# Performance work log

Measured on AMD Instinct MI355X. Metric: run time of the kernel, lower is better.

## Reference

```python
"""One layer of a hybrid diffusion / flow-matching backbone over latent tokens.

Inputs:
  x      (BATCH, SEQ, D_MODEL)      noisy latent tokens (flattened grid, row = t // GRID_W, col = t % GRID_W)
  c      (BATCH, D_MODEL)           per-sample conditioning vector (timestep + pooled condition)
  ctx    (BATCH, CTX_LEN, D_MODEL)  context tokens (un-noised prefix, no grid / no position)
  c_ctx  (D_MODEL,)                 learned constant modulation vector for context tokens
  + per-layer weights stacked along a leading DEPTH axis.
Output:
  (BATCH, SEQ, D_MODEL) latent stream after DEPTH layers.

Each layer: sandwich-RMSNorm + adaLN mixing sub-layer in which differential attention and
bidirectional gated linear attention (GLA) run in parallel from one combined input projection,
each branch is projected to D_MODEL, merged by per-channel sigmoid gates, then one output
projection; followed by a sandwich-RMSNorm + adaLN squared-ReLU MLP.
"""
import math
import jax, jax.numpy as jnp
from jax import lax
import numpy as np

D_MODEL = 1024
BATCH = 8
SEQ = 8192
DEPTH = 1

GRID_W = 64
CTX_LEN = 256
DA_HEADS = 8
DA_DH = 64
DA_DV = 2 * DA_DH
Q_BLOCK = 128
GLA_HEADS = 4
GLA_DK = D_MODEL // (2 * GLA_HEADS)
GLA_DV = D_MODEL // GLA_HEADS
GLA_GATE_RANK = 16
GLA_GATE_NORM = 16.0
GLA_CHUNK = 64
D_FF = 4 * D_MODEL
ROPE_THETA = 10000.0
ROPE_AXIS_DIM = DA_DH // 2
N_BRANCH = 2
N_MOD = 6
EPS = 1e-6
IN_WIDTHS = (DA_HEADS * 2 * DA_DH,
             DA_HEADS * 2 * DA_DH,
             DA_HEADS * DA_DV,
             GLA_HEADS * GLA_DK,
             GLA_HEADS * GLA_DK,
             GLA_HEADS * GLA_DV,
             2 * GLA_GATE_RANK,
             GLA_HEADS * GLA_DV,
             N_BRANCH * D_MODEL)
D_IN = sum(IN_WIDTHS)


def rms_norm(x, gain):
    xf = x.astype(jnp.float32)
    y = xf * lax.rsqrt(jnp.mean(xf * xf, axis=-1, keepdims=True) + EPS)
    return (y * gain.astype(jnp.float32)).astype(x.dtype)


def modulate(x, shift, scale):
    return x * (1.0 + scale) + shift


def axial_angles(T):
    rows = T // GRID_W
    r, col = jnp.meshgrid(jnp.arange(rows), jnp.arange(GRID_W), indexing='ij')
    inv = ROPE_THETA ** (-jnp.arange(0, ROPE_AXIS_DIM, 2, dtype=jnp.float32) / ROPE_AXIS_DIM)
    ang_r = r.reshape(-1, 1).astype(jnp.float32) * inv
    ang_c = col.reshape(-1, 1).astype(jnp.float32) * inv
    return ang_r, ang_c


def rotate_half_pairs(x, ang):
    cos = jnp.cos(ang)[:, None, None, :].astype(x.dtype)
    sin = jnp.sin(ang)[:, None, None, :].astype(x.dtype)
    x1, x2 = jnp.split(x, 2, axis=-1)
    return jnp.concatenate([x1 * cos - x2 * sin, x2 * cos + x1 * sin], axis=-1)


def axial_rope(x, ang_r, ang_c):
    return jnp.concatenate([rotate_half_pairs(x[..., :ROPE_AXIS_DIM], ang_r),
                            rotate_half_pairs(x[..., ROPE_AXIS_DIM:], ang_c)], axis=-1)


def diff_attend(q, k, v, lam):
    B, Tq = q.shape[:2]
    nblk = Tq // Q_BLOCK
    qb = q.reshape(B, nblk, Q_BLOCK, DA_HEADS, 2, DA_DH).swapaxes(0, 1)
    scale = DA_DH ** -0.5

    def block(qi):
        s = jnp.einsum('bqhcd,bkhcd->bhcqk', qi, k).astype(jnp.float32) * scale
        p = jax.nn.softmax(s, axis=-1)
        p = p[:, :, 0] - lam * p[:, :, 1]
        return jnp.einsum('bhqk,bkhe->bqhe', p.astype(v.dtype), v)

    o = lax.map(block, qb)
    return o.swapaxes(0, 1).reshape(B, Tq, DA_HEADS, DA_DV)


def gla_chunk_scan(q, k, v, g, state):
    B, H, T, _ = q.shape
    dv = v.shape[-1]
    n = T // GLA_CHUNK

    def chunks(a):
        return jnp.moveaxis(a.astype(jnp.float32).reshape(B, H, n, GLA_CHUNK, a.shape[-1]), 2, 0)

    tri = jnp.tril(jnp.ones((GLA_CHUNK, GLA_CHUNK), dtype=bool))[:, :, None]

    def step(S, inp):
        qc, kc, vc, gc = inp
        b = jnp.cumsum(gc, axis=2)
        o_inter = jnp.einsum('bhik,bhkv->bhiv', qc * jnp.exp(b), S)
        diff = b[:, :, :, None, :] - b[:, :, None, :, :]
        decay = jnp.where(tri, jnp.exp(jnp.where(tri, diff, 0.0)), 0.0)
        A = jnp.einsum('bhik,bhjk,bhijk->bhij', qc, kc, decay)
        o_intra = jnp.einsum('bhij,bhjv->bhiv', A, vc)
        b_last = b[:, :, -1:]
        S = jnp.exp(b_last)[:, :, 0, :, None] * S + jnp.einsum(
            'bhjk,bhjv->bhkv', kc * jnp.exp(b_last - b), vc)
        return S, o_inter + o_intra

    S, o = lax.scan(step, state.astype(jnp.float32), (chunks(q), chunks(k), chunks(v), chunks(g)))
    return jnp.moveaxis(o, 0, 2).reshape(B, H, T, dv), S


def gla_final_state(k, v, g):
    b = jnp.cumsum(g.astype(jnp.float32), axis=2)
    w = jnp.exp(b[:, :, -1:] - b)
    return jnp.einsum('bhtk,bhtv->bhkv', k.astype(jnp.float32) * w, v.astype(jnp.float32))


def flip_t(a):
    return jnp.flip(a, axis=2)


def gla_bidir(q, k, v, g_f, g_b, S_f, S_b):
    o_f, _ = gla_chunk_scan(q, k, v, g_f, S_f)
    o_b, _ = gla_chunk_scan(flip_t(q), flip_t(k), flip_t(v), flip_t(g_b), S_b)
    return o_f + flip_t(o_b)


def project(h, w_in, w_gate_up, b_gate_up):
    B, T = h.shape[:2]
    parts = jnp.split(h @ w_in, np.cumsum(IN_WIDTHS)[:-1].tolist(), axis=-1)
    da_q, da_k, da_v, gq, gk, gv, g_low, g_out, merge = parts
    da_q = da_q.reshape(B, T, DA_HEADS, 2, DA_DH)
    da_k = da_k.reshape(B, T, DA_HEADS, 2, DA_DH)
    da_v = da_v.reshape(B, T, DA_HEADS, DA_DV)

    def heads(a, d):
        return a.reshape(B, T, GLA_HEADS, d).transpose(0, 2, 1, 3)

    gq = heads(gq, GLA_DK) * (GLA_DK ** -0.5)
    gk = heads(gk, GLA_DK)
    gv = heads(gv, GLA_DV)
    gate = jnp.einsum('btzr,zrk->btzk', g_low.reshape(B, T, 2, GLA_GATE_RANK), w_gate_up) + b_gate_up
    gate = jax.nn.log_sigmoid(gate.astype(jnp.float32)) / GLA_GATE_NORM
    g_f = heads(gate[:, :, 0], GLA_DK)
    g_b = heads(gate[:, :, 1], GLA_DK)
    return da_q, da_k, da_v, gq, gk, gv, g_f, g_b, g_out, merge


def finish_and_merge(o_da, o_gla, g_out, merge, p, lam_init):
    B, T = o_da.shape[:2]
    y_da = (rms_norm(o_da, p['da_head_norm']) * (1.0 - lam_init)).reshape(B, T, DA_HEADS * DA_DV)
    o_gla = jnp.swapaxes(o_gla, 1, 2).astype(g_out.dtype)
    y_gla = (rms_norm(o_gla, p['gla_head_norm'])
             * jax.nn.silu(g_out.reshape(B, T, GLA_HEADS, GLA_DV))).reshape(B, T, GLA_HEADS * GLA_DV)
    gates = jax.nn.sigmoid(merge).reshape(B, T, N_BRANCH, D_MODEL)
    y = gates[:, :, 0] * (y_da @ p['w_branch_da']) + gates[:, :, 1] * (y_gla @ p['w_branch_gla'])
    return y @ p['w_out']


def sq_relu_mlp(h, w_ff1, w_ff2):
    return jnp.square(jax.nn.relu(h @ w_ff1)) @ w_ff2


def trunk_layer(x, ctx, mod_lat, mod_ctx, p, layer_idx, update_ctx):
    T = x.shape[1]
    lam_init = 0.8 - 0.6 * math.exp(-0.3 * layer_idx)
    f32 = jnp.float32
    lam = (jnp.exp(jnp.sum(p['lambda_q1'].astype(f32) * p['lambda_k1'].astype(f32)))
           - jnp.exp(jnp.sum(p['lambda_q2'].astype(f32) * p['lambda_k2'].astype(f32))) + lam_init)
    sh1, sc1, gt1, sh2, sc2, gt2 = jnp.split(mod_lat, N_MOD, axis=-1)
    csh1, csc1, cgt1, csh2, csc2, cgt2 = jnp.split(mod_ctx, N_MOD, axis=-1)

    h = modulate(rms_norm(x, p['pre_norm1']), sh1, sc1)
    hc = modulate(rms_norm(ctx, p['pre_norm1']), csh1, csc1)
    da_q, da_k, da_v, gq, gk, gv, g_f, g_b, g_out, merge = project(h, p['w_in'], p['w_gate_up'], p['b_gate_up'])
    cda_q, cda_k, cda_v, cgq, cgk, cgv, cg_f, cg_b, cg_out, cmerge = project(hc, p['w_in'], p['w_gate_up'], p['b_gate_up'])

    ang_r, ang_c = axial_angles(T)
    q_lat = axial_rope(da_q, ang_r, ang_c)
    k_lat = axial_rope(da_k, ang_r, ang_c)
    k_all = jnp.concatenate([k_lat, cda_k], axis=1)
    v_all = jnp.concatenate([da_v, cda_v], axis=1)
    o_da = diff_attend(q_lat, k_all, v_all, lam)

    S_f = gla_final_state(cgk, cgv, cg_f)
    S_b = gla_final_state(flip_t(cgk), flip_t(cgv), flip_t(cg_b))
    o_gla = gla_bidir(gq, gk, gv, g_f, g_b, S_f, S_b)

    y = finish_and_merge(o_da, o_gla, g_out, merge, p, lam_init)
    x_new = x + gt1 * rms_norm(y, p['post_norm1'])

    h2 = modulate(rms_norm(x_new, p['pre_norm2']), sh2, sc2)
    x_new = x_new + gt2 * rms_norm(sq_relu_mlp(h2, p['w_ff1'], p['w_ff2']), p['post_norm2'])

    if update_ctx:
        o_da_c = diff_attend(cda_q, cda_k, cda_v, lam)
        zero_state = jnp.zeros_like(S_f)
        o_gla_c = gla_bidir(cgq, cgk, cgv, cg_f, cg_b, zero_state, zero_state)
        yc = finish_and_merge(o_da_c, o_gla_c, cg_out, cmerge, p, lam_init)
        ctx = ctx + cgt1 * rms_norm(yc, p['post_norm1'])
        hc2 = modulate(rms_norm(ctx, p['pre_norm2']), csh2, csc2)
        ctx = ctx + cgt2 * rms_norm(sq_relu_mlp(hc2, p['w_ff1'], p['w_ff2']), p['post_norm2'])
    return x_new, ctx


def setup_inputs(seed: int = 0) -> dict:
    key = jax.random.key(seed)
    ks = jax.random.split(key, 26)
    D = D_MODEL
    nrm = jax.random.normal
    f32 = jnp.float32

    def gain(k, d):
        return 1.0 + 0.05 * nrm(k, (DEPTH, d), f32)

    return {
        'x': nrm(ks[0], (BATCH, SEQ, D), f32),
        'c': nrm(ks[1], (BATCH, D), f32),
        'ctx': nrm(ks[2], (BATCH, CTX_LEN, D), f32),
        'c_ctx': nrm(ks[3], (D,), f32),
        'w_mod': nrm(ks[4], (DEPTH, D, N_MOD * D), f32) * (0.5 * D ** -0.5),
        'b_mod': 0.01 * nrm(ks[5], (DEPTH, N_MOD * D), f32),
        'pre_norm1': gain(ks[6], D),
        'w_in': nrm(ks[7], (DEPTH, D, D_IN), f32) * D ** -0.5,
        'w_gate_up': nrm(ks[8], (DEPTH, 2, GLA_GATE_RANK, GLA_HEADS * GLA_DK), f32) * GLA_GATE_RANK ** -0.5,
        'b_gate_up': 0.1 * nrm(ks[9], (DEPTH, 2, GLA_HEADS * GLA_DK), f32),
        'lambda_q1': 0.1 * nrm(ks[10], (DEPTH, DA_DH), f32),
        'lambda_k1': 0.1 * nrm(ks[11], (DEPTH, DA_DH), f32),
        'lambda_q2': 0.1 * nrm(ks[12], (DEPTH, DA_DH), f32),
        'lambda_k2': 0.1 * nrm(ks[13], (DEPTH, DA_DH), f32),
        'da_head_norm': gain(ks[14], DA_DV),
        'gla_head_norm': gain(ks[15], GLA_DV),
        'w_branch_da': nrm(ks[16], (DEPTH, DA_HEADS * DA_DV, D), f32) * (DA_HEADS * DA_DV) ** -0.5,
        'w_branch_gla': nrm(ks[17], (DEPTH, GLA_HEADS * GLA_DV, D), f32) * (GLA_HEADS * GLA_DV) ** -0.5,
        'w_out': nrm(ks[18], (DEPTH, D, D), f32) * D ** -0.5,
        'post_norm1': gain(ks[19], D),
        'pre_norm2': gain(ks[20], D),
        'w_ff1': nrm(ks[21], (DEPTH, D, D_FF), f32) * D ** -0.5,
        'w_ff2': nrm(ks[22], (DEPTH, D_FF, D), f32) * D_FF ** -0.5,
        'post_norm2': gain(ks[23], D),
    }


def reference(x, c, ctx, c_ctx, w_mod, b_mod, pre_norm1, w_in, w_gate_up, b_gate_up,
              lambda_q1, lambda_k1, lambda_q2, lambda_k2, da_head_norm, gla_head_norm,
              w_branch_da, w_branch_gla, w_out, post_norm1, pre_norm2, w_ff1, w_ff2, post_norm2):
    for layer in range(DEPTH):
        mod_lat = (jax.nn.silu(c) @ w_mod[layer] + b_mod[layer])[:, None, :]
        mod_ctx = (jax.nn.silu(c_ctx) @ w_mod[layer] + b_mod[layer])[None, None, :]
        p = {
            'pre_norm1': pre_norm1[layer], 'w_in': w_in[layer],
            'w_gate_up': w_gate_up[layer], 'b_gate_up': b_gate_up[layer],
            'lambda_q1': lambda_q1[layer], 'lambda_k1': lambda_k1[layer],
            'lambda_q2': lambda_q2[layer], 'lambda_k2': lambda_k2[layer],
            'da_head_norm': da_head_norm[layer], 'gla_head_norm': gla_head_norm[layer],
            'w_branch_da': w_branch_da[layer], 'w_branch_gla': w_branch_gla[layer],
            'w_out': w_out[layer], 'post_norm1': post_norm1[layer],
            'pre_norm2': pre_norm2[layer], 'w_ff1': w_ff1[layer], 'w_ff2': w_ff2[layer],
            'post_norm2': post_norm2[layer],
        }
        x, ctx = trunk_layer(x, ctx, mod_lat, mod_ctx, p, layer, layer + 1 < DEPTH)
    return x
```

## Files before the change

### kernel.hip

```cpp
#include <hip/hip_runtime.h>
#include <hip/hip_cooperative_groups.h>
#include <cstdio>
namespace cg = cooperative_groups;

typedef unsigned short bf16_t;
typedef short bf16x8 __attribute__((ext_vector_type(8)));
typedef float f32x16 __attribute__((ext_vector_type(16)));
typedef float f32x4 __attribute__((ext_vector_type(4)));
typedef float f32x2 __attribute__((ext_vector_type(2)));
typedef __bf16 bf2_t __attribute__((ext_vector_type(2)));
typedef _Float16 h4_t __attribute__((ext_vector_type(4)));

#define DI __device__ __forceinline__
#define MFMA32(a, b, c) __builtin_amdgcn_mfma_f32_32x32x16_bf16((a), (b), (c), 0, 0, 0)

constexpr int NT = 512;
constexpr int TLAT = 8192, NB = 8, NLAT = 65536, NROW = 67584, TKV = 8448;
constexpr float EPS = 1e-6f;
constexpr size_t MiB = 1048576;
constexpr size_t OFF_WIN = 0;
constexpr size_t OFF_WDA = OFF_WIN + 8448ull * 1024 * 2;
constexpr size_t OFF_WGLA = OFF_WDA + 2 * MiB;
constexpr size_t OFF_WOUT = OFF_WGLA + 2 * MiB;
constexpr size_t OFF_WFF1 = OFF_WOUT + 2 * MiB;
constexpr size_t OFF_WFF2 = OFF_WFF1 + 8 * MiB;
constexpr size_t OFF_MODP = OFF_WFF2 + 8 * MiB;
constexpr size_t OFF_ROPE = OFF_MODP + 16ull * 9 * 6144 * 4;
constexpr size_t OFF_GLOW = OFF_ROPE + 16384;
constexpr size_t R_H = 64 * MiB;
constexpr size_t R_Q = R_H + 132 * MiB;
constexpr size_t R_K = R_Q + 128 * MiB;
constexpr size_t R_VT = R_K + 132 * MiB;
constexpr size_t R_GQ = R_VT + 132 * MiB;
constexpr size_t R_GK = R_GQ + 64 * MiB;
constexpr size_t R_GVT = R_GK + 66 * MiB;
constexpr size_t R_SG = R_GVT + 132 * MiB;
constexpr size_t WS_END = R_SG + 128 * MiB;
static_assert(OFF_GLOW + 67584ull * 32 * 4 <= R_H, "small region overflow");
static_assert(WS_END <= 1024 * MiB, "workspace overflow");
constexpr size_t R_BF = R_Q;
constexpr size_t R_BB = R_Q + 66 * MiB;
constexpr size_t R_OF = R_K + 4 * MiB;
constexpr size_t R_OB = R_VT;
constexpr size_t R_YGLA = R_GQ;
constexpr size_t R_Y = R_GVT;
constexpr size_t R_Y2 = R_SG;
constexpr size_t R_H2 = R_H;
constexpr size_t R_U = R_Q;
constexpr size_t R_Y3 = R_GVT;

struct Params {
    const float *x, *c, *ctx, *c_ctx, *w_mod, *b_mod, *pre_norm1, *w_in, *w_gate_up, *b_gate_up;
    const float *lq1, *lk1, *lq2, *lk2, *da_hn, *gla_hn, *w_bda, *w_bgla, *w_out, *post_norm1, *pre_norm2, *w_ff1, *w_ff2, *post_norm2;
    float* out;
    char* ws;
};

DI unsigned pk2(float a, float b) { f32x2 v = {a, b}; bf2_t r = __builtin_convertvector(v, bf2_t); return __builtin_bit_cast(unsigned, r); }
DI bf16_t bf1(float a) { __bf16 r = (__bf16)a; return __builtin_bit_cast(unsigned short, r); }
DI float bflo(unsigned v) { return __uint_as_float(v << 16); }
DI float bfhi(unsigned v) { return __uint_as_float(v & 0xffff0000u); }
DI float wave_sum(float v) {
#pragma unroll
    for (int o = 32; o >= 1; o >>= 1) v += __shfl_xor(v, o);
    return v;
}
DI int get_tid() { int t = threadIdx.x; asm volatile("" : "+v"(t)); return t; }
DI float sigmoidf_(float x) { return 1.0f / (1.0f + __expf(-x)); }

template <int MODE>
DI void repack(const float* __restrict__ src, int K, int Nsrc, bf16_t* __restrict__ dst, int Nd, long gtid, long gsz) {
    const long total = (long)Nd * (K / 8);
    for (long it = gtid; it < total; it += gsz) {
        const int n = (int)(it % Nd), kc = (int)(it / Nd);
        int col = n; bool valid = true;
        if (MODE == 1) { if (n < 5120) col = n; else if (n < 8192) col = n + 32; else if (n < 8224) col = n - 8192 + 5120; else valid = false; }
        float v[8];
#pragma unroll
        for (int j = 0; j < 8; ++j) v[j] = valid ? src[(size_t)(kc * 8 + j) * Nsrc + col] : 0.f;
        uint4 o; o.x = pk2(v[0], v[1]); o.y = pk2(v[2], v[3]); o.z = pk2(v[4], v[5]); o.w = pk2(v[6], v[7]);
        *(uint4*)(dst + (size_t)n * K + kc * 8) = o;
    }
}

DI void sincos_acc(float a, float& s, float& c) {
    const float q = rintf(a * 0.63661977236758134f);
    float r = fmaf(-q, 1.5703125f, a); r = fmaf(-q, 4.837512969970703125e-4f, r); r = fmaf(-q, 7.54978995489188216e-8f, r);
    const float r2 = r * r;
    const float sp = r + r * r2 * (-1.6666666666e-1f + r2 * (8.3333333333e-3f + r2 * (-1.98412698e-4f + r2 * 2.7557319e-6f)));
    const float cp = 1.0f + r2 * (-0.5f + r2 * (4.16666666667e-2f + r2 * (-1.38888888889e-3f + r2 * (2.48015873e-5f + r2 * -2.75573192e-7f))));
    const int qi = ((int)q) & 3;
    s = (qi == 0) ? sp : (qi == 1) ? cp : (qi == 2) ? -sp : -cp;
    c = (qi == 0) ? cp : (qi == 1) ? -sp : (qi == 2) ? -cp : sp;
}

DI void phase_prep(const Params& p, char* smem) {
    const int tid = get_tid();
    const long gsz = (long)gridDim.x * NT, gtid = (long)blockIdx.x * NT + tid;
    char* ws = p.ws;
    repack<1>(p.w_in, 1024, 8224, (bf16_t*)(ws + OFF_WIN), 8448, gtid, gsz);
    repack<0>(p.w_bda, 1024, 1024, (bf16_t*)(ws + OFF_WDA), 1024, gtid, gsz);
    repack<0>(p.w_bgla, 1024, 1024, (bf16_t*)(ws + OFF_WGLA), 1024, gtid, gsz);
    repack<0>(p.w_out, 1024, 1024, (bf16_t*)(ws + OFF_WOUT), 1024, gtid, gsz);
    repack<0>(p.w_ff1, 1024, 4096, (bf16_t*)(ws + OFF_WFF1), 4096, gtid, gsz);
    repack<0>(p.w_ff2, 4096, 1024, (bf16_t*)(ws + OFF_WFF2), 1024, gtid, gsz);
    if (gtid < 2048) {
        const int pos = (int)gtid >> 4, f = (int)gtid & 15;
        const float inv = exp2f(-(float)f * (13.287712379549449f / 16.0f));
        float s, c; sincos_acc((float)pos * inv, s, c);
        float* rt = (float*)(ws + OFF_ROPE);
        rt[gtid] = c; rt[2048 + gtid] = s;
    }
    float* sil = (float*)smem;
    float* modp = (float*)(ws + OFF_MODP);
    for (int item = blockIdx.x; item < 192; item += gridDim.x) {
        const int cb = item % 12, ks = item / 12;
        __syncthreads();
        for (int i = tid; i < 9 * 64; i += NT) {
            const int r = i >> 6, kk = i & 63;
            const float v = (r < 8) ? p.c[r * 1024 + ks * 64 + kk] : p.c_ctx[ks * 64 + kk];
            sil[i] = v * sigmoidf_(v);
        }
        __syncthreads();
        const int n = cb * 512 + tid;
        float acc[9];
#pragma unroll
        for (int r = 0; r < 9; ++r) acc[r] = 0.f;
        for (int kk = 0; kk < 64; ++kk) {
            const float w = p.w_mod[(size_t)(ks * 64 + kk) * 6144 + n];
#pragma unroll
            for (int r = 0; r < 9; ++r) acc[r] = fmaf(sil[r * 64 + kk], w, acc[r]);
        }
#pragma unroll
        for (int r = 0; r < 9; ++r) modp[(size_t)(ks * 9 + r) * 6144 + n] = acc[r];
    }
}

DI void load_mod(const Params& p, int r, int which, float* dst) {
    const float* modp = (const float*)(p.ws + OFF_MODP);
    for (int n = threadIdx.x; n < 1024; n += NT) {
        float a = p.b_mod[which * 1024 + n];
#pragma unroll
        for (int ks = 0; ks < 16; ++ks) a += modp[(size_t)(ks * 9 + r) * 6144 + which * 1024 + n];
        dst[n] = a;
    }
}

DI void phase_h(const Params& p, char* smem) {
    float* md = (float*)smem;
    const int tid = get_tid(), lane = tid & 63, w = tid >> 6;
    bf16_t* H = (bf16_t*)(p.ws + R_H);
    for (int tile = blockIdx.x; tile < 264; tile += gridDim.x) {
        const int r = tile < 256 ? (tile >> 5) : 8;
        __syncthreads();
        load_mod(p, r, 0, md); load_mod(p, r, 1, md + 1024);
        __syncthreads();
        for (int i = 0; i < 32; ++i) {
            const int row = tile * 256 + w * 32 + i;
            const float* src = row < NLAT ? p.x + (size_t)row * 1024 : p.ctx + (size_t)(row - NLAT) * 1024;
            f32x4 v[4]; float ss = 0.f;
#pragma unroll
            for (int j = 0; j < 4; ++j) { v[j] = *(const f32x4*)(src + lane * 4 + 256 * j); ss += v[j].x * v[j].x + v[j].y * v[j].y + v[j].z * v[j].z + v[j].w * v[j].w; }
            ss = wave_sum(ss);
            const float rs = rsqrtf(ss * (1.0f / 1024.0f) + EPS);
#pragma unroll
            for (int j = 0; j < 4; ++j) {
                const int col = lane * 4 + 256 * j;
                const f32x4 g = *(const f32x4*)(p.pre_norm1 + col);
                const f32x4 sh = *(const f32x4*)(md + col), sc = *(const f32x4*)(md + 1024 + col);
                const float o0 = v[j].x * rs * g.x * (1.f + sc.x) + sh.x, o1 = v[j].y * rs * g.y * (1.f + sc.y) + sh.y;
                const float o2 = v[j].z * rs * g.z * (1.f + sc.z) + sh.z, o3 = v[j].w * rs * g.w * (1.f + sc.w) + sh.w;
                uint2 o; o.x = pk2(o0, o1); o.y = pk2(o2, o3);
                *(uint2*)(H + (size_t)row * 1024 + col) = o;
            }
        }
    }
}

typedef __attribute__((address_space(3))) unsigned lds_u32;
DI lds_u32* to_lds(const void* p) { return (lds_u32*)(unsigned)(size_t)p; }
#define GLDS16(src, dst) __builtin_amdgcn_global_load_lds((const unsigned*)(src), to_lds(dst), 16, 0, 0)

template <class Epi>
DI void gemm_tile(const bf16_t* A, int lda, const bf16_t* B, int ldb, int K, int m0, int n0, char* smem, Epi& epi) {
    const int tid = get_tid(), lane = tid & 63, w = tid >> 6, wm = w >> 2, wn = w & 3, l31 = lane & 31, hh = lane >> 5;
    f32x16 acc[4][2];
#pragma unroll
    for (int i = 0; i < 4; ++i)
#pragma unroll
        for (int j = 0; j < 2; ++j)
#pragma unroll
            for (int e = 0; e < 16; ++e) acc[i][j][e] = 0.f;
    const int srow = 8 * w + (lane >> 3), schunk = (lane & 7) ^ (4 * (w & 1) + (lane >> 4));
    const bf16_t* ga = A + (size_t)(m0 + srow) * lda + schunk * 8;
    const bf16_t* gb = B + (size_t)(n0 + srow) * ldb + schunk * 8;
    const int sw = (l31 >> 1) & 7;
    const int aofs = (128 * wm + l31) * 128, bofs = 32768 + (64 * wn + l31) * 128;
    char* sdst = smem + w * 1024;
#define GEMM_STAGE(buf, kt_) do { _Pragma("unroll") for (int i = 0; i < 4; ++i) { \
        GLDS16(ga + (size_t)i * 64 * lda + (kt_) * 64, sdst + (buf) * 65536 + i * 8192); \
        GLDS16(gb + (size_t)i * 64 * ldb + (kt_) * 64, sdst + (buf) * 65536 + 32768 + i * 8192); } } while (0)
    GEMM_STAGE(0, 0);
    asm volatile("s_waitcnt vmcnt(0)" ::: "memory");
    __syncthreads();
    const int KT = K >> 6;
    for (int kt = 0; kt < KT; ++kt) {
        const int cur = kt & 1;
        if (kt + 1 < KT) GEMM_STAGE(cur ^ 1, kt + 1);
        const char* sb = smem + cur * 65536;
#pragma unroll
        for (int ks = 0; ks < 4; ++ks) {
            const int co = ((2 * ks + hh) ^ sw) << 4;
            bf16x8 af[4], bf[2];
#pragma unroll
            for (int mi = 0; mi < 4; ++mi) af[mi] = *(const bf16x8*)(sb + aofs + mi * 4096 + co);
#pragma unroll
            for (int ni = 0; ni < 2; ++ni) bf[ni] = *(const bf16x8*)(sb + bofs + ni * 4096 + co);
#pragma unroll
            for (int mi = 0; mi < 4; ++mi)
#pragma unroll
                for (int ni = 0; ni < 2; ++ni) acc[mi][ni] = MFMA32(bf[ni], af[mi], acc[mi][ni]);
        }
        asm volatile("s_waitcnt vmcnt(0)" ::: "memory");
        __syncthreads();
    }
#undef GEMM_STAGE
#pragma unroll
    for (int mi = 0; mi < 4; ++mi)
#pragma unroll
        for (int ni = 0; ni < 2; ++ni) { epi(m0 + 128 * wm + 32 * mi + l31, n0 + 64 * wn + 32 * ni, acc[mi][ni], hh); asm volatile("" ::: "memory"); }
}

DI void tile_map(int id, int MT, int NTl, int& mt, int& nt) {
    const int x = id & 7, local = id >> 3, mtx = MT >> 3;
    const int full = mtx >> 2, per = 4 * NTl;
    int patch = local / per, wv = local - patch * per, pm = 4;
    if (patch >= full) { patch = full; wv = local - full * per; pm = mtx - full * 4; }
    const int mo = wv % pm; nt = wv / pm;
    mt = (patch * 4 + mo) * 8 + x;
}

template <class Epi>
DI void gemm_phase(const bf16_t* A, int lda, const bf16_t* B, int ldb, int K, int MT, int NTl, char* smem, Epi& epi) {
    const int total = MT * NTl;
    for (int id = blockIdx.x; id < total; id += gridDim.x) {
        int mt, nt; tile_map(id, MT, NTl, mt, nt);
        gemm_tile(A, lda, B, ldb, K, mt * 256, nt * 256, smem, epi);
    }
}

struct EpiIn {
    bf16_t *Q, *Kk, *Vt, *gq, *gk, *gvT, *sg, *mg; float* glow; const float* rope;
    DI void operator()(int row, int cb, const f32x16& v, int hh) const {
        if (cb >= 8224) return;
        const bool lat = row < NLAT;
        int b, t;
        if (lat) { b = row >> 13; t = row & 8191; } else { const int r2 = row - NLAT; b = r2 >> 8; t = TLAT + (r2 & 255); }
        if (cb < 2048) {
            const bool isq = cb < 1024;
            if (isq && !lat) return;
            const int c = cb & 1023, head = c >> 7, comp = (c >> 6) & 1, half = (c >> 5) & 1;
            float o[16];
            if (lat) {
                const int pos = half ? (t & 63) : (t >> 6);
                const float* cs = rope + pos * 16; const float* sn = rope + 2048 + pos * 16;
#pragma unroll
                for (int g = 0; g < 2; ++g) {
                    const f32x4 c4 = *(const f32x4*)(cs + 8 * g + 4 * hh), s4 = *(const f32x4*)(sn + 8 * g + 4 * hh);
#pragma unroll
                    for (int j = 0; j < 4; ++j) {
                        const float x1 = v[4 * g + j], x2 = v[4 * (g + 2) + j];
                        o[4 * g + j] = x1 * c4[j] - x2 * s4[j];
                        o[4 * (g + 2) + j] = x2 * c4[j] + x1 * s4[j];
                    }
                }
            } else {
#pragma unroll
                for (int e = 0; e < 16; ++e) o[e] = v[e];
            }
            const float scl = isq ? 0.125f * 1.4426950408889634f : 1.0f;
            bf16_t* dst = isq ? Q + ((size_t)((b * 8 + head) * 2 + comp) * TLAT + t) * 64 : Kk + ((size_t)((b * 8 + head) * 2 + comp) * TKV + t) * 64;
#pragma unroll
            for (int g = 0; g < 4; ++g) {
                uint2 u; u.x = pk2(o[4 * g] * scl, o[4 * g + 1] * scl); u.y = pk2(o[4 * g + 2] * scl, o[4 * g + 3] * scl);
                *(uint2*)(dst + 32 * half + 8 * g + 4 * hh) = u;
            }
        } else if (cb < 3072) {
            const int c = cb - 2048, head = c >> 7, dv0 = c & 127;
            bf16_t* dst = Vt + (size_t)((b * 8 + head) * 128 + dv0) * TKV + t;
#pragma unroll
            for (int e = 0; e < 16; ++e) dst[(size_t)(8 * (e >> 2) + 4 * hh + (e & 3)) * TKV] = bf1(v[e]);
        } else if (cb < 4096) {
            const bool isq = cb < 3584;
            if (isq && !lat) return;
            const int c = (cb - 3072) & 511;
            const float scl = isq ? 0.08838834764831845f : 1.0f;
            bf16_t* dst = (isq ? gq : gk) + (size_t)row * 512 + c;
#pragma unroll
            for (int g = 0; g < 4; ++g) {
                uint2 u; u.x = pk2(v[4 * g] * scl, v[4 * g + 1] * scl); u.y = pk2(v[4 * g + 2] * scl, v[4 * g + 3] * scl);
                *(uint2*)(dst + 8 * g + 4 * hh) = u;
            }
        } else if (cb < 5120) {
            const int c = cb - 4096, head = c >> 8, dv0 = c & 255;
            bf16_t* dst = gvT + (size_t)((b * 4 + head) * 256 + dv0) * TKV + t;
#pragma unroll
            for (int e = 0; e < 16; ++e) dst[(size_t)(8 * (e >> 2) + 4 * hh + (e & 3)) * TKV] = bf1(v[e]);
        } else if (cb < 6144) {
            if (!lat) return;
            bf16_t* dst = sg + (size_t)row * 1024 + (cb - 5120);
#pragma unroll
            for (int g = 0; g < 4; ++g) {
                float s[4];
#pragma unroll
                for (int j = 0; j < 4; ++j) { const float xx = v[4 * g + j]; s[j] = xx * sigmoidf_(xx); }
                uint2 u; u.x = pk2(s[0], s[1]); u.y = pk2(s[2], s[3]);
                *(uint2*)(dst + 8 * g + 4 * hh) = u;
            }
        } else if (cb < 8192) {
            if (!lat) return;
            bf16_t* dst = mg + (size_t)row * 2048 + (cb - 6144);
#pragma unroll
            for (int g = 0; g < 4; ++g) {
                uint2 u; u.x = pk2(sigmoidf_(v[4 * g]), sigmoidf_(v[4 * g + 1])); u.y = pk2(sigmoidf_(v[4 * g + 2]), sigmoidf_(v[4 * g + 3]));
                *(uint2*)(dst + 8 * g + 4 * hh) = u;
            }
        } else {
            float* dst = glow + (size_t)row * 32;
#pragma unroll
            for (int g = 0; g < 4; ++g) { f32x4 u = {v[4 * g], v[4 * g + 1], v[4 * g + 2], v[4 * g + 3]}; *(f32x4*)(dst + 8 * g + 4 * hh) = u; }
        }
    }
};

struct EpiGate0 {
    bf16_t* Y; const bf16_t* mg;
    DI void operator()(int row, int cb, const f32x16& v, int hh) const {
#pragma unroll
        for (int g = 0; g < 4; ++g) {
            const int col = cb + 8 * g + 4 * hh;
            const uint2 m = *(const uint2*)(mg + (size_t)row * 2048 + col);
            uint2 u; u.x = pk2(v[4 * g] * bflo(m.x), v[4 * g + 1] * bfhi(m.x)); u.y = pk2(v[4 * g + 2] * bflo(m.y), v[4 * g + 3] * bfhi(m.y));
            *(uint2*)(Y + (size_t)row * 1024 + col) = u;
        }
    }
};
struct EpiGate1 {
    bf16_t* Y; const bf16_t* mg;
    DI void operator()(int row, int cb, const f32x16& v, int hh) const {
#pragma unroll
        for (int g = 0; g < 4; ++g) {
            const int col = cb + 8 * g + 4 * hh;
            const uint2 m = *(const uint2*)(mg + (size_t)row * 2048 + 1024 + col);
            const uint2 pr = *(const uint2*)(Y + (size_t)row * 1024 + col);
            uint2 u; u.x = pk2(bflo(pr.x) + v[4 * g] * bflo(m.x), bfhi(pr.x) + v[4 * g + 1] * bfhi(m.x));
            u.y = pk2(bflo(pr.y) + v[4 * g + 2] * bflo(m.y), bfhi(pr.y) + v[4 * g + 3] * bfhi(m.y));
            *(uint2*)(Y + (size_t)row * 1024 + col) = u;
        }
    }
};
template <int ACT>
struct EpiStore {
    bf16_t* O; int ldo;
    DI void operator()(int row, int cb, const f32x16& v, int hh) const {
#pragma unroll
        for (int g = 0; g < 4; ++g) {
            float s[4];
#pragma unroll
            for (int j = 0; j < 4; ++j) { float xx = v[4 * g + j]; if (ACT == 1) { xx = fmaxf(xx, 0.f); xx = xx * xx; } s[j] = xx; }
            uint2 u; u.x = pk2(s[0], s[1]); u.y = pk2(s[2], s[3]);
            *(uint2*)(O + (size_t)row * ldo + cb + 8 * g + 4 * hh) = u;
        }
    }
};

DI int kappa(int r) { return (r & ~12) | ((r & 4) << 1) | ((r & 8) >> 1); }

DI float xhalf_max(float v) {
    typedef unsigned u32x2 __attribute__((ext_vector_type(2)));
    const unsigned u = __float_as_uint(v);
    const u32x2 r = __builtin_amdgcn_permlane32_swap(u, u, false, false);
    return fmaxf(__uint_as_float(r[0]), __uint_as_float(r[1]));
}
DI float xhalf_sum(float v) {
    typedef unsigned u32x2 __attribute__((ext_vector_type(2)));
    const unsigned u = __float_as_uint(v);
    const u32x2 r = __builtin_amdgcn_permlane32_swap(u, u, false, false);
    return __uint_as_float(r[0]) + __uint_as_float(r[1]);
}
DI float max16(const f32x16& s) {
    const float a = fmaxf(fmaxf(fmaxf(s[0], s[1]), fmaxf(s[2], s[3])), fmaxf(fmaxf(s[4], s[5]), fmaxf(s[6], s[7])));
    const float b = fmaxf(fmaxf(fmaxf(s[8], s[9]), fmaxf(s[10], s[11])), fmaxf(fmaxf(s[12], s[13]), fmaxf(s[14], s[15])));
    return fmaxf(a, b);
}

DI void phase_attn(const Params& p, char* smem) {
    const int tid = get_tid(), lane = tid & 63, w = tid >> 6, l31 = lane & 31, hh = lane >> 5;
    const int g = w >> 1, comp = w & 1;
    const bf16_t* Q = (const bf16_t*)(p.ws + R_Q);
    const bf16_t* Kk = (const bf16_t*)(p.ws + R_K);
    const bf16_t* Vt = (const bf16_t*)(p.ws + R_VT);
    bf16_t* YDA = (bf16_t*)(p.ws + R_H);
    float d1 = 0.f, d2 = 0.f;
    for (int i = 0; i < 64; ++i) { d1 += p.lq1[i] * p.lk1[i]; d2 += p.lq2[i] * p.lk2[i]; }
    const float lam = __expf(d1) - __expf(d2) + 0.2f;
    const int krs = 8 * w + (lane >> 3), kcs = (lane & 7) ^ (4 * (w & 1) + (lane >> 4));
    const int vrs = 4 * w + (lane >> 4), vcs = (lane & 15) ^ ((4 * w + (lane >> 4)) & 15);
    const int krow = kappa(l31);
    const int ksw = (krow >> 1) & 7, vsw = l31 & 15;
    float* xbuf = (float*)smem + g * 4096;
    char* sdst = smem + w * 1024;
    for (int id = blockIdx.x; id < 4096; id += gridDim.x) {
        const int x = id & 7, j = id >> 3, bh = (j >> 6) * 8 + x, qt = j & 63;
        const int b = bh >> 3, h = bh & 7;
        const bf16_t* qp = Q + ((size_t)(bh * 2 + comp) * TLAT + qt * 128 + g * 32 + l31) * 64 + hh * 8;
        bf16x8 qf[4];
#pragma unroll
        for (int ks = 0; ks < 4; ++ks) qf[ks] = *(const bf16x8*)(qp + ks * 16);
        const bf16_t* gk0 = Kk + ((size_t)(bh * 2 + 0) * TKV + krs) * 64 + kcs * 8;
        const bf16_t* gk1 = gk0 + (size_t)TKV * 64;
        const bf16_t* gv = Vt + ((size_t)bh * 128 + vrs) * TKV + vcs * 8;
#define ATT_STAGE(buf, kt_) do { _Pragma("unroll") for (int jj = 0; jj < 2; ++jj) { \
            GLDS16(gk0 + (size_t)((kt_) * 128 + 64 * jj) * 64, sdst + (buf) * 65536 + jj * 8192); \
            GLDS16(gk1 + (size_t)((kt_) * 128 + 64 * jj) * 64, sdst + (buf) * 65536 + 16384 + jj * 8192); } \
            _Pragma("unroll") for (int jj = 0; jj < 4; ++jj) GLDS16(gv + (size_t)(32 * jj) * TKV + (kt_) * 128, sdst + (buf) * 65536 + 32768 + jj * 8192); } while (0)
        f32x16 O[4];
#pragma unroll
        for (int d = 0; d < 4; ++d)
#pragma unroll
            for (int e = 0; e < 16; ++e) O[d][e] = 0.f;
        float m = -INFINITY, l = 0.f;
        __syncthreads();
        ATT_STAGE(0, 0);
        asm volatile("s_waitcnt vmcnt(0)" ::: "memory");
        __syncthreads();
        constexpr int NKT = TKV / 128;
        for (int kt = 0; kt < NKT; ++kt) {
            const int cur = kt & 1;
            if (kt + 1 < NKT) ATT_STAGE(cur ^ 1, kt + 1);
            const char* sb = smem + cur * 65536;
            const char* skc = sb + comp * 16384;
            f32x16 S[4];
#pragma unroll
            for (int sub = 0; sub < 4; ++sub) {
#pragma unroll
                for (int e = 0; e < 16; ++e) S[sub][e] = 0.f;
#pragma unroll
                for (int ks = 0; ks < 4; ++ks) {
                    const bf16x8 kf = *(const bf16x8*)(skc + (32 * sub + krow) * 128 + (((2 * ks + hh) ^ ksw) << 4));
                    S[sub] = MFMA32(kf, qf[ks], S[sub]);
                }
            }
            float mt = fmaxf(fmaxf(max16(S[0]), max16(S[1])), fmaxf(max16(S[2]), max16(S[3])));
            mt = xhalf_max(mt);
            if (__any(mt > m + 8.0f)) {
                const float mn = fmaxf(m, mt);
                const float al = __builtin_amdgcn_exp2f(m - mn);
                l *= al;
#pragma unroll
                for (int d = 0; d < 4; ++d)
#pragma unroll
                    for (int e = 0; e < 16; ++e) O[d][e] *= al;
                m = mn;
            }
#pragma unroll
            for (int sub = 0; sub < 4; ++sub) {
                float pv[16];
#pragma unroll
                for (int e = 0; e < 16; ++e) { pv[e] = __builtin_amdgcn_exp2f(S[sub][e] - m); l += pv[e]; }
                typedef unsigned u32x4 __attribute__((ext_vector_type(4)));
                const u32x4 ua = {pk2(pv[0], pv[1]), pk2(pv[2], pv[3]), pk2(pv[4], pv[5]), pk2(pv[6], pv[7])};
                const u32x4 ub = {pk2(pv[8], pv[9]), pk2(pv[10], pv[11]), pk2(pv[12], pv[13]), pk2(pv[14], pv[15])};
                const bf16x8 pb0 = __builtin_bit_cast(bf16x8, ua), pb1 = __builtin_bit_cast(bf16x8, ub);
#pragma unroll
                for (int dt = 0; dt < 4; ++dt) {
                    const char* vr = sb + 32768 + (32 * dt + l31) * 256;
                    const bf16x8 v0 = *(const bf16x8*)(vr + (((4 * sub + hh) ^ vsw) << 4));
                    const bf16x8 v1 = *(const bf16x8*)(vr + (((4 * sub + 2 + hh) ^ vsw) << 4));
                    O[dt] = MFMA32(v0, pb0, O[dt]);
                    O[dt] = MFMA32(v1, pb1, O[dt]);
                }
            }
            asm volatile("s_waitcnt vmcnt(0)" ::: "memory");
            __syncthreads();
        }
#undef ATT_STAGE
        l = xhalf_sum(l);
        if (comp == 1) {
            const float i1 = lam / l;
#pragma unroll
            for (int d = 0; d < 4; ++d)
#pragma unroll
                for (int e = 0; e < 16; ++e) xbuf[(d * 16 + e) * 64 + lane] = O[d][e] * i1;
        }
        __syncthreads();
        if (comp == 0) {
            const float i0 = 1.0f / l;
            float ss = 0.f;
#pragma unroll
            for (int d = 0; d < 4; ++d)
#pragma unroll
                for (int e = 0; e < 16; ++e) { const float o = O[d][e] * i0 - xbuf[(d * 16 + e) * 64 + lane]; O[d][e] = o; ss += o * o; }
            ss = xhalf_sum(ss);
            const float rs = rsqrtf(ss * (1.0f / 128.0f) + EPS) * 0.8f;
            const int t = qt * 128 + g * 32 + l31;
            bf16_t* dst = YDA + ((size_t)b * TLAT + t) * 1024 + h * 128;
#pragma unroll
            for (int d = 0; d < 4; ++d)
#pragma unroll
                for (int gg = 0; gg < 4; ++gg) {
                    const int dv = 32 * d + 8 * gg + 4 * hh;
                    const f32x4 hn = *(const f32x4*)(p.da_hn + dv);
                    uint2 u; u.x = pk2(O[d][4 * gg] * rs * hn.x, O[d][4 * gg + 1] * rs * hn.y); u.y = pk2(O[d][4 * gg + 2] * rs * hn.z, O[d][4 * gg + 3] * rs * hn.w);
                    *(uint2*)(dst + dv) = u;
                }
        }
    }
}

DI void phase_gate(const Params& p, char* smem) {
    const int tid = get_tid();
    const float* glow = (const float*)(p.ws + OFF_GLOW);
    float* sg = (float*)smem;
    float wf[16], wb[16];
#pragma unroll
    for (int r = 0; r < 16; ++r) { wf[r] = p.w_gate_up[(size_t)r * 512 + tid]; wb[r] = p.w_gate_up[(size_t)(16 + r) * 512 + tid]; }
    const float biasf = p.b_gate_up[tid], biasb = p.b_gate_up[512 + tid];
    _Float16* BF = (_Float16*)(p.ws + R_BF);
    _Float16* BB = (_Float16*)(p.ws + R_BB);
    for (int ch = blockIdx.x; ch < 1056; ch += gridDim.x) {
        __syncthreads();
        *(f32x4*)(sg + tid * 4) = *(const f32x4*)(glow + (size_t)ch * 2048 + tid * 4);
        __syncthreads();
        float run = 0.f;
#pragma unroll 4
        for (int i = 0; i < 64; ++i) {
            const float* gl = sg + i * 32;
            float a = biasf;
#pragma unroll
            for (int r = 0; r < 16; ++r) a = fmaf(gl[r], wf[r], a);
            const float ls = fminf(a, 0.f) - __logf(1.0f + __expf(-fabsf(a)));
            run += ls * (1.0f / 16.0f);
            BF[(size_t)(ch * 64 + i) * 512 + tid] = (_Float16)run;
        }
        run = 0.f;
#pragma unroll 4
        for (int i = 63; i >= 0; --i) {
            const float* gl = sg + i * 32 + 16;
            float a = biasb;
#pragma unroll
            for (int r = 0; r < 16; ++r) a = fmaf(gl[r], wb[r], a);
            const float ls = fminf(a, 0.f) - __logf(1.0f + __expf(-fabsf(a)));
            run += ls * (1.0f / 16.0f);
            BB[(size_t)(ch * 64 + i) * 512 + tid] = (_Float16)run;
        }
    }
}

struct GlaRegs { uint2 k[2][2], q[2][2], bb[2][2], bl[2][2]; uint4 v[4]; };

DI void phase_gla(const Params& p, char* smem) {
    if (blockIdx.x >= 64) return;
    const int tid = get_tid(), lane = tid & 63, w = tid >> 6, l31 = lane & 31, hh = lane >> 5;
    const int unit = blockIdx.x, dir = unit & 1, bh = unit >> 1, b = bh >> 2, h = bh & 3;
    const bf16_t* gq = (const bf16_t*)(p.ws + R_GQ);
    const bf16_t* gk = (const bf16_t*)(p.ws + R_GK);
    const bf16_t* gvT = (const bf16_t*)(p.ws + R_GVT) + (size_t)bh * 256 * TKV;
    const _Float16* B16 = (const _Float16*)(p.ws + (dir ? R_BB : R_BF));
    bf16_t* Oo = (bf16_t*)(p.ws + (dir ? R_OB : R_OF));
    char* sQt = smem;
    char* sKt = smem + 16384;
    char* sKh = smem + 32768;
    char* sVT = smem + 49152;
    char* sA = smem + 81920;
    float* sD = (float*)(smem + 90112);
    f32x16 S[4];
#pragma unroll
    for (int k = 0; k < 4; ++k)
#pragma unroll
        for (int e = 0; e < 16; ++e) S[k][e] = 0.f;
    const int sw = (l31 >> 1) & 7;
    GlaRegs R;
    auto chunk_info = [&](int step, int& rowbase, int& tcol, bool& emit) {
        if (step < 4) { const int cc = dir ? 3 - step : step; rowbase = NLAT + b * 256 + cc * 64; tcol = TLAT + cc * 64; emit = false; }
        else { const int cc = dir ? 127 - (step - 4) : step - 4; rowbase = b * TLAT + cc * 64; tcol = cc * 64; emit = true; }
    };
    auto load_chunk = [&](int step) {
        int rowbase, tcol; bool emit; chunk_info(step, rowbase, tcol, emit);
        const int rl = rowbase + (dir ? 0 : 63);
#pragma unroll
        for (int i = 0; i < 2; ++i) {
            const int item = tid + NT * i, tok = item >> 4, c = item & 15, d0 = 16 * (c >> 1) + 4 * (c & 1);
            const size_t ro = (size_t)(rowbase + tok) * 512 + h * 128 + d0;
            R.k[i][0] = *(const uint2*)(gk + ro); R.k[i][1] = *(const uint2*)(gk + ro + 8);
            if (emit) { R.q[i][0] = *(const uint2*)(gq + ro); R.q[i][1] = *(const uint2*)(gq + ro + 8); }
            else { R.q[i][0] = make_uint2(0, 0); R.q[i][1] = make_uint2(0, 0); }
            R.bb[i][0] = *(const uint2*)(B16 + ro); R.bb[i][1] = *(const uint2*)(B16 + ro + 8);
            const size_t rlo = (size_t)rl * 512 + h * 128 + d0;
            R.bl[i][0] = *(const uint2*)(B16 + rlo); R.bl[i][1] = *(const uint2*)(B16 + rlo + 8);
        }
#pragma unroll
        for (int i = 0; i < 4; ++i) R.v[i] = *(const uint4*)(gvT + (size_t)((tid >> 3) + 64 * i) * TKV + tcol + (tid & 7) * 8);
    };
    auto stage_chunk = [&]() {
#pragma unroll
        for (int i = 0; i < 2; ++i) {
            const int item = tid + NT * i, tok = item >> 4, c = item & 15, d0 = 16 * (c >> 1) + 4 * (c & 1);
            float qo[8], ko[8];
#pragma unroll
            for (int g = 0; g < 2; ++g) {
                const h4_t bv = __builtin_bit_cast(h4_t, R.bb[i][g]), lv = __builtin_bit_cast(h4_t, R.bl[i][g]);
                const float kk[4] = {bflo(R.k[i][g].x), bfhi(R.k[i][g].x), bflo(R.k[i][g].y), bfhi(R.k[i][g].y)};
                const float qq[4] = {bflo(R.q[i][g].x), bfhi(R.q[i][g].x), bflo(R.q[i][g].y), bfhi(R.q[i][g].y)};
#pragma unroll
                for (int j = 0; j < 4; ++j) {
                    const float bb = (float)bv[j], bl = (float)lv[j];
                    qo[4 * g + j] = qq[j] * __expf(bb);
                    ko[4 * g + j] = kk[j] * __expf(-bb);
                    const float kh = kk[j] * __expf(bl - bb);
                    const int dk = d0 + 8 * g + j;
                    *(bf16_t*)(sKh + dk * 128 + ((((tok >> 3) ^ ((dk >> 1) & 7))) << 4) + (tok & 7) * 2) = bf1(kh);
                    if (tok == 0) sD[dk] = __expf(bl);
                }
            }
            const int po = tok * 256 + ((c ^ (tok & 15)) << 4);
            uint4 uq, uk;
            uq.x = pk2(qo[0], qo[1]); uq.y = pk2(qo[2], qo[3]); uq.z = pk2(qo[4], qo[5]); uq.w = pk2(qo[6], qo[7]);
            uk.x = pk2(ko[0], ko[1]); uk.y = pk2(ko[2], ko[3]); uk.z = pk2(ko[4], ko[5]); uk.w = pk2(ko[6], ko[7]);
            *(uint4*)(sQt + po) = uq; *(uint4*)(sKt + po) = uk;
        }
#pragma unroll
        for (int i = 0; i < 4; ++i) {
            const int row = (tid >> 3) + 64 * i, scn = tid & 7;
            *(uint4*)(sVT + row * 128 + ((scn ^ ((row >> 1) & 7)) << 4)) = R.v[i];
        }
    };
    load_chunk(0);
    for (int step = 0; step < 132; ++step) {
        int rowbase, tcol; bool emit; chunk_info(step, rowbase, tcol, emit);
        stage_chunk();
        __syncthreads();
        if (step + 1 < 132) load_chunk(step + 1);
        const int dvb = 32 * w;
        if (emit) {
            if (w < 4) {
                const int ti = w >> 1, tj = w & 1;
                f32x16 a;
#pragma unroll
                for (int e = 0; e < 16; ++e) a[e] = 0.f;
                const bool dead = dir ? (tj < ti) : (tj > ti);
                if (!dead) {
#pragma unroll
                    for (int ks = 0; ks < 8; ++ks) {
                        const int ri = 32 * ti + l31, rj = 32 * tj + l31, c = 2 * ks + hh;
                        const bf16x8 af = *(const bf16x8*)(sQt + ri * 256 + ((c ^ (ri & 15)) << 4));
                        const bf16x8 bf = *(const bf16x8*)(sKt + rj * 256 + ((c ^ (rj & 15)) << 4));
                        a = MFMA32(af, bf, a);
                    }
                }
                const int jj = 32 * tj + l31;
#pragma unroll
                for (int e = 0; e < 16; ++e) {
                    const int ii = 32 * ti + (e & 3) + 8 * (e >> 2) + 4 * hh;
                    const bool keep = dir ? (jj >= ii) : (jj <= ii);
                    *(bf16_t*)(sA + ii * 128 + ((((jj >> 3) ^ ((ii >> 1) & 7))) << 4) + (jj & 7) * 2) = bf1(keep ? a[e] : 0.f);
                }
            }
            f32x16 o[2];
#pragma unroll
            for (int mt = 0; mt < 2; ++mt)
#pragma unroll
                for (int e = 0; e < 16; ++e) o[mt][e] = 0.f;
#pragma unroll
            for (int kt = 0; kt < 4; ++kt)
#pragma unroll
                for (int s = 0; s < 2; ++s) {
                    typedef unsigned u32x4 __attribute__((ext_vector_type(4)));
                    u32x4 pu = {pk2(S[kt][8 * s], S[kt][8 * s + 1]), pk2(S[kt][8 * s + 2], S[kt][8 * s + 3]), pk2(S[kt][8 * s + 4], S[kt][8 * s + 5]), pk2(S[kt][8 * s + 6], S[kt][8 * s + 7])};
                    const bf16x8 sf = __builtin_bit_cast(bf16x8, pu);
#pragma unroll
                    for (int mt = 0; mt < 2; ++mt) {
                        const int ri = 32 * mt + l31, c = 4 * kt + 2 * s + hh;
                        const bf16x8 af = *(const bf16x8*)(sQt + ri * 256 + ((c ^ (ri & 15)) << 4));
                        o[mt] = MFMA32(af, sf, o[mt]);
                    }
                }
            __syncthreads();
#pragma unroll
            for (int s2 = 0; s2 < 4; ++s2) {
                const int c = 2 * s2 + hh;
                const bf16x8 vf = *(const bf16x8*)(sVT + (dvb + l31) * 128 + ((c ^ sw) << 4));
#pragma unroll
                for (int mt = 0; mt < 2; ++mt) {
                    const bf16x8 af = *(const bf16x8*)(sA + (32 * mt + l31) * 128 + ((c ^ sw) << 4));
                    o[mt] = MFMA32(af, vf, o[mt]);
                }
            }
            bf16_t* od = Oo + (size_t)rowbase * 1024 + h * 256 + dvb + l31;
#pragma unroll
            for (int mt = 0; mt < 2; ++mt)
#pragma unroll
                for (int e = 0; e < 16; ++e) od[(size_t)(32 * mt + (e & 3) + 8 * (e >> 2) + 4 * hh) * 1024] = bf1(o[mt][e]);
        }
#pragma unroll
        for (int kt = 0; kt < 4; ++kt)
#pragma unroll
            for (int e = 0; e < 16; ++e) S[kt][e] *= sD[32 * kt + (e & 3) + 8 * (e >> 2) + 4 * hh];
#pragma unroll
        for (int s2 = 0; s2 < 4; ++s2) {
            const int c = 2 * s2 + hh;
            const bf16x8 vf = *(const bf16x8*)(sVT + (dvb + l31) * 128 + ((c ^ sw) << 4));
#pragma unroll
            for (int kt = 0; kt < 4; ++kt) {
                const bf16x8 af = *(const bf16x8*)(sKh + (32 * kt + l31) * 128 + ((c ^ sw) << 4));
                S[kt] = MFMA32(af, vf, S[kt]);
            }
        }
        __syncthreads();
    }
}

DI void phase_combine(const Params& p) {
    const int tid = get_tid(), lane = tid & 63, w = tid >> 6;
    const bf16_t* OF = (const bf16_t*)(p.ws + R_OF);
    const bf16_t* OB = (const bf16_t*)(p.ws + R_OB);
    const bf16_t* SG = (const bf16_t*)(p.ws + R_SG);
    bf16_t* Y = (bf16_t*)(p.ws + R_YGLA);
    for (int row = blockIdx.x * 8 + w; row < NLAT; row += gridDim.x * 8) {
        const size_t o = (size_t)row * 1024 + lane * 16;
        const uint4 a0 = *(const uint4*)(OF + o), a1 = *(const uint4*)(OF + o + 8);
        const uint4 b0 = *(const uint4*)(OB + o), b1 = *(const uint4*)(OB + o + 8);
        const uint4 g0 = *(const uint4*)(SG + o), g1 = *(const uint4*)(SG + o + 8);
        const unsigned au[8] = {a0.x, a0.y, a0.z, a0.w, a1.x, a1.y, a1.z, a1.w};
        const unsigned bu[8] = {b0.x, b0.y, b0.z, b0.w, b1.x, b1.y, b1.z, b1.w};
        const unsigned gu[8] = {g0.x, g0.y, g0.z, g0.w, g1.x, g1.y, g1.z, g1.w};
        float v[16]; float ss = 0.f;
#pragma unroll
        for (int e = 0; e < 8; ++e) { v[2 * e] = bflo(au[e]) + bflo(bu[e]); v[2 * e + 1] = bfhi(au[e]) + bfhi(bu[e]); ss += v[2 * e] * v[2 * e] + v[2 * e + 1] * v[2 * e + 1]; }
#pragma unroll
        for (int of = 8; of >= 1; of >>= 1) ss += __shfl_xor(ss, of);
        const float rs = rsqrtf(ss * (1.0f / 256.0f) + EPS);
        const float* gn = p.gla_hn + ((lane * 16) & 255);
        unsigned ou[8];
#pragma unroll
        for (int e = 0; e < 8; ++e) ou[e] = pk2(v[2 * e] * rs * gn[2 * e] * bflo(gu[e]), v[2 * e + 1] * rs * gn[2 * e + 1] * bfhi(gu[e]));
        *(uint4*)(Y + o) = make_uint4(ou[0], ou[1], ou[2], ou[3]);
        *(uint4*)(Y + o + 8) = make_uint4(ou[4], ou[5], ou[6], ou[7]);
    }
}

template <int MODE>
DI void phase_rows(const Params& p, char* smem) {
    float* md = (float*)smem;
    const int tid = get_tid(), lane = tid & 63, w = tid >> 6;
    const bf16_t* Yin = (const bf16_t*)(p.ws + (MODE == 0 ? R_Y2 : R_Y3));
    bf16_t* H2 = (bf16_t*)(p.ws + R_H2);
    const float* pn = MODE == 0 ? p.post_norm1 : p.post_norm2;
    for (int tile = blockIdx.x; tile < 256; tile += gridDim.x) {
        const int r = tile >> 5;
        __syncthreads();
        if (MODE == 0) { load_mod(p, r, 2, md); load_mod(p, r, 3, md + 1024); load_mod(p, r, 4, md + 2048); }
        else load_mod(p, r, 5, md);
        __syncthreads();
        for (int i = 0; i < 32; ++i) {
            const int row = tile * 256 + w * 32 + i;
            float y[16]; float ss = 0.f;
#pragma unroll
            for (int j = 0; j < 4; ++j) {
                const uint2 u = *(const uint2*)(Yin + (size_t)row * 1024 + lane * 4 + 256 * j);
                y[4 * j] = bflo(u.x); y[4 * j + 1] = bfhi(u.x); y[4 * j + 2] = bflo(u.y); y[4 * j + 3] = bfhi(u.y);
                ss += y[4 * j] * y[4 * j] + y[4 * j + 1] * y[4 * j + 1] + y[4 * j + 2] * y[4 * j + 2] + y[4 * j + 3] * y[4 * j + 3];
            }
            ss = wave_sum(ss);
            const float rs = rsqrtf(ss * (1.0f / 1024.0f) + EPS);
            float xn[16]; float s2 = 0.f;
#pragma unroll
            for (int j = 0; j < 4; ++j) {
                const int col = lane * 4 + 256 * j;
                const float* xs = (MODE == 0 ? p.x : (const float*)p.out) + (size_t)row * 1024 + col;
                const f32x4 xv = *(const f32x4*)xs, g = *(const f32x4*)(pn + col), gt = *(const f32x4*)(md + col);
#pragma unroll
                for (int e = 0; e < 4; ++e) { xn[4 * j + e] = xv[e] + gt[e] * (y[4 * j + e] * rs * g[e]); s2 += xn[4 * j + e] * xn[4 * j + e]; }
                f32x4 ov = {xn[4 * j], xn[4 * j + 1], xn[4 * j + 2], xn[4 * j + 3]};
                *(f32x4*)(p.out + (size_t)row * 1024 + col) = ov;
            }
            if (MODE == 0) {
                s2 = wave_sum(s2);
                const float rs2 = rsqrtf(s2 * (1.0f / 1024.0f) + EPS);
#pragma unroll
                for (int j = 0; j < 4; ++j) {
                    const int col = lane * 4 + 256 * j;
                    const f32x4 g = *(const f32x4*)(p.pre_norm2 + col), sh = *(const f32x4*)(md + 1024 + col), sc = *(const f32x4*)(md + 2048 + col);
                    float o[4];
#pragma unroll
                    for (int e = 0; e < 4; ++e) o[e] = xn[4 * j + e] * rs2 * g[e] * (1.f + sc[e]) + sh[e];
                    uint2 u; u.x = pk2(o[0], o[1]); u.y = pk2(o[2], o[3]);
                    *(uint2*)(H2 + (size_t)row * 1024 + col) = u;
                }
            }
        }
    }
}

__global__ void __launch_bounds__(NT) fwd_megakernel(Params p) {
    __shared__ __attribute__((aligned(16))) char smem[131072];
    cg::grid_group grid = cg::this_grid();
    char* ws = p.ws;
    phase_prep(p, smem);
    grid.sync();
    phase_h(p, smem);
    grid.sync();
    {
        EpiIn e; e.Q = (bf16_t*)(ws + R_Q); e.Kk = (bf16_t*)(ws + R_K); e.Vt = (bf16_t*)(ws + R_VT); e.gq = (bf16_t*)(ws + R_GQ); e.gk = (bf16_t*)(ws + R_GK);
        e.gvT = (bf16_t*)(ws + R_GVT); e.sg = (bf16_t*)(ws + R_SG); e.mg = (bf16_t*)p.out; e.glow = (float*)(ws + OFF_GLOW); e.rope = (const float*)(ws + OFF_ROPE);
        gemm_phase((const bf16_t*)(ws + R_H), 1024, (const bf16_t*)(ws + OFF_WIN), 1024, 1024, 264, 33, smem, e);
    }
    grid.sync();
    phase_attn(p, smem);
    grid.sync();
    phase_gate(p, smem);
    grid.sync();
    phase_gla(p, smem);
    grid.sync();
    phase_combine(p);
    grid.sync();
    {
        EpiGate0 e0; e0.Y = (bf16_t*)(ws + R_Y); e0.mg = (const bf16_t*)p.out;
        gemm_phase((const bf16_t*)(ws + R_H), 1024, (const bf16_t*)(ws + OFF_WDA), 1024, 1024, 256, 4, smem, e0);
        EpiGate1 e1; e1.Y = (bf16_t*)(ws + R_Y); e1.mg = (const bf16_t*)p.out;
        gemm_phase((const bf16_t*)(ws + R_YGLA), 1024, (const bf16_t*)(ws + OFF_WGLA), 1024, 1024, 256, 4, smem, e1);
    }
    grid.sync();
    {
        EpiStore<0> e; e.O = (bf16_t*)(ws + R_Y2); e.ldo = 1024;
        gemm_phase((const bf16_t*)(ws + R_Y), 1024, (const bf16_t*)(ws + OFF_WOUT), 1024, 1024, 256, 4, smem, e);
    }
    grid.sync();
    phase_rows<0>(p, smem);
    grid.sync();
    {
        EpiStore<1> e; e.O = (bf16_t*)(ws + R_U); e.ldo = 4096;
        gemm_phase((const bf16_t*)(ws + R_H2), 1024, (const bf16_t*)(ws + OFF_WFF1), 1024, 1024, 256, 16, smem, e);
    }
    grid.sync();
    {
        EpiStore<0> e; e.O = (bf16_t*)(ws + R_Y3); e.ldo = 1024;
        gemm_phase((const bf16_t*)(ws + R_U), 4096, (const bf16_t*)(ws + OFF_WFF2), 4096, 4096, 256, 4, smem, e);
    }
    grid.sync();
    phase_rows<1>(p, smem);
}

extern "C" void kernel_launch(void* const* d_in, const int* in_sizes, int n_in, void* d_out, int out_size, void* d_ws, size_t ws_size, hipStream_t stream) {
    static int grid_blocks = 0;
    if (!grid_blocks) {
        int dev = 0, cus = 0, per_cu = 0;
        hipGetDevice(&dev);
        hipDeviceGetAttribute(&cus, hipDeviceAttributeMultiprocessorCount, dev);
        hipOccupancyMaxActiveBlocksPerMultiprocessor(&per_cu, fwd_megakernel, NT, 0);
        if (per_cu < 1) per_cu = 1;
        grid_blocks = cus * per_cu;
        if (grid_blocks > 256) grid_blocks = 256;
    }
    Params p{};
    const float* const* in = (const float* const*)d_in;
    p.x = in[0]; p.c = in[1]; p.ctx = in[2]; p.c_ctx = in[3]; p.w_mod = in[4]; p.b_mod = in[5]; p.pre_norm1 = in[6]; p.w_in = in[7];
    p.w_gate_up = in[8]; p.b_gate_up = in[9]; p.lq1 = in[10]; p.lk1 = in[11]; p.lq2 = in[12]; p.lk2 = in[13]; p.da_hn = in[14]; p.gla_hn = in[15];
    p.w_bda = in[16]; p.w_bgla = in[17]; p.w_out = in[18]; p.post_norm1 = in[19]; p.pre_norm2 = in[20]; p.w_ff1 = in[21]; p.w_ff2 = in[22]; p.post_norm2 = in[23];
    p.out = (float*)d_out; p.ws = (char*)d_ws;
    void* args[] = {&p};
    hipError_t e = hipLaunchCooperativeKernel((void*)fwd_megakernel, dim3(grid_blocks), dim3(NT), args, 0, stream);
    if (e != hipSuccess) fprintf(stderr, "cooperative launch failed: %s (grid %d)\n", hipGetErrorString(e), grid_blocks);
}
```

Measured before the change: 9.316 ms.

## Add softmax max-bound fast path, cross-tile GEMM prefetch, custom grid barrier, GLA/gate overlap

Several ideas land at once. The K-projection epilogue records a per-head max key norm so attention can bound the logits from Cauchy-Schwarz and skip online-max rescaling when the bound is small. The GEMM prefetches the first K-tile of the block's next output tile, and V/gv outputs are computed with swapped MFMA operands for transposed stores. A lightweight atomic grid barrier replaces cooperative grid.sync, the DA gate GEMM runs on idle blocks during the GLA phase, and the sD scaling loads are vectorized. This adds more complexity and a hand-written barrier, and the fast path depends on the bound check to stay numerically safe.

Measured after the change: 8.662 ms. -7.0%, faster.

```diff
diff --git a/kernel.hip b/kernel.hip
--- a/kernel.hip
+++ b/kernel.hip
@@ -27,6 +27,8 @@
 constexpr size_t OFF_MODP = OFF_WFF2 + 8 * MiB;
 constexpr size_t OFF_ROPE = OFF_MODP + 16ull * 9 * 6144 * 4;
 constexpr size_t OFF_GLOW = OFF_ROPE + 16384;
+constexpr size_t OFF_KMAX = OFF_GLOW + 67584ull * 32 * 4;
+constexpr size_t OFF_BAR = OFF_KMAX + 1024;
 constexpr size_t R_H = 64 * MiB;
 constexpr size_t R_Q = R_H + 132 * MiB;
 constexpr size_t R_K = R_Q + 128 * MiB;
@@ -36,7 +38,7 @@
 constexpr size_t R_GVT = R_GK + 66 * MiB;
 constexpr size_t R_SG = R_GVT + 132 * MiB;
 constexpr size_t WS_END = R_SG + 128 * MiB;
-static_assert(OFF_GLOW + 67584ull * 32 * 4 <= R_H, "small region overflow");
+static_assert(OFF_BAR + 1024 <= R_H, "small region overflow");
 static_assert(WS_END <= 1024 * MiB, "workspace overflow");
 constexpr size_t R_BF = R_Q;
 constexpr size_t R_BB = R_Q + 66 * MiB;
@@ -104,6 +106,7 @@
     repack<0>(p.w_out, 1024, 1024, (bf16_t*)(ws + OFF_WOUT), 1024, gtid, gsz);
     repack<0>(p.w_ff1, 1024, 4096, (bf16_t*)(ws + OFF_WFF1), 4096, gtid, gsz);
     repack<0>(p.w_ff2, 4096, 1024, (bf16_t*)(ws + OFF_WFF2), 1024, gtid, gsz);
+    if (gtid < 256) ((float*)(ws + OFF_KMAX))[gtid] = 0.f;
     if (gtid < 2048) {
         const int pos = (int)gtid >> 4, f = (int)gtid & 15;
         const float inv = exp2f(-(float)f * (13.287712379549449f / 16.0f));
@@ -181,8 +184,8 @@
 DI lds_u32* to_lds(const void* p) { return (lds_u32*)(unsigned)(size_t)p; }
 #define GLDS16(src, dst) __builtin_amdgcn_global_load_lds((const unsigned*)(src), to_lds(dst), 16, 0, 0)
 
-template <class Epi>
-DI void gemm_tile(const bf16_t* A, int lda, const bf16_t* B, int ldb, int K, int m0, int n0, char* smem, Epi& epi) {
+template <bool SWAP, class Epi>
+DI void gemm_tile(const bf16_t* A, int lda, const bf16_t* B, int ldb, int K, int m0, int n0, bool first, bool has_next, int nm0, int nn0, char* smem, Epi& epi) {
     const int tid = get_tid(), lane = tid & 63, w = tid >> 6, wm = w >> 2, wn = w & 3, l31 = lane & 31, hh = lane >> 5;
     f32x16 acc[4][2];
 #pragma unroll
@@ -194,19 +197,24 @@
     const int srow = 8 * w + (lane >> 3), schunk = (lane & 7) ^ (4 * (w & 1) + (lane >> 4));
     const bf16_t* ga = A + (size_t)(m0 + srow) * lda + schunk * 8;
     const bf16_t* gb = B + (size_t)(n0 + srow) * ldb + schunk * 8;
+    const bf16_t* nga = A + (size_t)(nm0 + srow) * lda + schunk * 8;
+    const bf16_t* ngb = B + (size_t)(nn0 + srow) * ldb + schunk * 8;
     const int sw = (l31 >> 1) & 7;
     const int aofs = (128 * wm + l31) * 128, bofs = 32768 + (64 * wn + l31) * 128;
     char* sdst = smem + w * 1024;
-#define GEMM_STAGE(buf, kt_) do { _Pragma("unroll") for (int i = 0; i < 4; ++i) { \
-        GLDS16(ga + (size_t)i * 64 * lda + (kt_) * 64, sdst + (buf) * 65536 + i * 8192); \
-        GLDS16(gb + (size_t)i * 64 * ldb + (kt_) * 64, sdst + (buf) * 65536 + 32768 + i * 8192); } } while (0)
-    GEMM_STAGE(0, 0);
-    asm volatile("s_waitcnt vmcnt(0)" ::: "memory");
-    __syncthreads();
+#define GEMM_STAGE(pa, pb, buf, kt_) do { _Pragma("unroll") for (int i = 0; i < 4; ++i) { \
+        GLDS16(pa + (size_t)i * 64 * lda + (kt_) * 64, sdst + (buf) * 65536 + i * 8192); \
+        GLDS16(pb + (size_t)i * 64 * ldb + (kt_) * 64, sdst + (buf) * 65536 + 32768 + i * 8192); } } while (0)
+    if (first) {
+        GEMM_STAGE(ga, gb, 0, 0);
+        asm volatile("s_waitcnt vmcnt(0)" ::: "memory");
+        __syncthreads();
+    }
     const int KT = K >> 6;
     for (int kt = 0; kt < KT; ++kt) {
         const int cur = kt & 1;
-        if (kt + 1 < KT) GEMM_STAGE(cur ^ 1, kt + 1);
+        if (kt + 1 < KT) GEMM_STAGE(ga, gb, cur ^ 1, kt + 1);
+        else if (has_next) GEMM_STAGE(nga, ngb, cur ^ 1, 0);
         const char* sb = smem + cur * 65536;
 #pragma unroll
         for (int ks = 0; ks < 4; ++ks) {
@@ -219,7 +227,7 @@
 #pragma unroll
             for (int mi = 0; mi < 4; ++mi)
 #pragma unroll
-                for (int ni = 0; ni < 2; ++ni) acc[mi][ni] = MFMA32(bf[ni], af[mi], acc[mi][ni]);
+                for (int ni = 0; ni < 2; ++ni) acc[mi][ni] = SWAP ? MFMA32(af[mi], bf[ni], acc[mi][ni]) : MFMA32(bf[ni], af[mi], acc[mi][ni]);
         }
         asm volatile("s_waitcnt vmcnt(0)" ::: "memory");
         __syncthreads();
@@ -228,7 +236,11 @@
 #pragma unroll
     for (int mi = 0; mi < 4; ++mi)
 #pragma unroll
-        for (int ni = 0; ni < 2; ++ni) { epi(m0 + 128 * wm + 32 * mi + l31, n0 + 64 * wn + 32 * ni, acc[mi][ni], hh); asm volatile("" ::: "memory"); }
+        for (int ni = 0; ni < 2; ++ni) {
+            if constexpr (SWAP) epi.vt(m0 + 128 * wm + 32 * mi + 4 * hh, n0 + 64 * wn + 32 * ni + l31, acc[mi][ni]);
+            else epi(m0 + 128 * wm + 32 * mi + l31, n0 + 64 * wn + 32 * ni, acc[mi][ni], hh);
+            asm volatile("" ::: "memory");
+        }
 }
 
 DI void tile_map(int id, int MT, int NTl, int& mt, int& nt) {
@@ -240,17 +252,48 @@
     mt = (patch * 4 + mo) * 8 + x;
 }
 
+template <bool VSWAP, class Epi>
+DI void gemm_phase_ex(const bf16_t* A, int lda, const bf16_t* B, int ldb, int K, int MT, int NTl, char* smem, Epi& epi, int bid, int nblk) {
+    const int total = MT * NTl;
+    bool first = true;
+    for (int id = bid; id < total; id += nblk) {
+        int mt, nt, mt2 = 0, nt2 = 0; tile_map(id, MT, NTl, mt, nt);
+        const bool has_next = id + nblk < total;
+        if (has_next) tile_map(id + nblk, MT, NTl, mt2, nt2);
+        if constexpr (VSWAP) { if (Epi::is_vt(nt)) { gemm_tile<true>(A, lda, B, ldb, K, mt * 256, nt * 256, first, has_next, mt2 * 256, nt2 * 256, smem, epi); first = false; continue; } }
+        gemm_tile<false>(A, lda, B, ldb, K, mt * 256, nt * 256, first, has_next, mt2 * 256, nt2 * 256, smem, epi);
+        first = false;
+    }
+}
 template <class Epi>
 DI void gemm_phase(const bf16_t* A, int lda, const bf16_t* B, int ldb, int K, int MT, int NTl, char* smem, Epi& epi) {
-    const int total = MT * NTl;
-    for (int id = blockIdx.x; id < total; id += gridDim.x) {
-        int mt, nt; tile_map(id, MT, NTl, mt, nt);
-        gemm_tile(A, lda, B, ldb, K, mt * 256, nt * 256, smem, epi);
-    }
-}
-
+    gemm_phase_ex<false>(A, lda, B, ldb, K, MT, NTl, smem, epi, blockIdx.x, gridDim.x);
+}
+
+DI float xhalf_max(float v) {
+    typedef unsigned u32x2 __attribute__((ext_vector_type(2)));
+    const unsigned u = __float_as_uint(v);
+    const u32x2 r = __builtin_amdgcn_permlane32_swap(u, u, false, false);
+    return fmaxf(__uint_as_float(r[0]), __uint_as_float(r[1]));
+}
+DI float xhalf_sum(float v) {
+    typedef unsigned u32x2 __attribute__((ext_vector_type(2)));
+    const unsigned u = __float_as_uint(v);
+    const u32x2 r = __builtin_amdgcn_permlane32_swap(u, u, false, false);
+    return __uint_as_float(r[0]) + __uint_as_float(r[1]);
+}
 struct EpiIn {
-    bf16_t *Q, *Kk, *Vt, *gq, *gk, *gvT, *sg, *mg; float* glow; const float* rope;
+    bf16_t *Q, *Kk, *Vt, *gq, *gk, *gvT, *sg, *mg; float* glow; const float* rope; float* kmax;
+    static DI bool is_vt(int nt) { return (nt >= 8 && nt < 12) || (nt >= 16 && nt < 20); }
+    DI void vt(int row0, int col, const f32x16& v) const {
+        int b, t;
+        if (row0 < NLAT) { b = row0 >> 13; t = row0 & 8191; } else { const int r2 = row0 - NLAT; b = r2 >> 8; t = TLAT + (r2 & 255); }
+        bf16_t* dst;
+        if (col < 3072) { const int c = col - 2048; dst = Vt + (size_t)((b * 8 + (c >> 7)) * 128 + (c & 127)) * TKV + t; }
+        else { const int c = col - 4096; dst = gvT + (size_t)((b * 4 + (c >> 8)) * 256 + (c & 255)) * TKV + t; }
+#pragma unroll
+        for (int g = 0; g < 4; ++g) { uint2 u; u.x = pk2(v[4 * g], v[4 * g + 1]); u.y = pk2(v[4 * g + 2], v[4 * g + 3]); *(uint2*)(dst + 8 * g) = u; }
+    }
     DI void operator()(int row, int cb, const f32x16& v, int hh) const {
         if (cb >= 8224) return;
         const bool lat = row < NLAT;
@@ -278,6 +321,15 @@
 #pragma unroll
                 for (int e = 0; e < 16; ++e) o[e] = v[e];
             }
+            if (!isq) {
+                float ssq = 0.f;
+#pragma unroll
+                for (int e = 0; e < 16; ++e) ssq += o[e] * o[e];
+                ssq = xhalf_sum(ssq);
+#pragma unroll
+                for (int of = 16; of >= 1; of >>= 1) ssq = fmaxf(ssq, __shfl_xor(ssq, of));
+                if ((threadIdx.x & 63) == 0) atomicMax((unsigned*)(kmax + ((b * 8 + head) * 2 + comp) * 2 + half), __float_as_uint(ssq));
+            }
             const float scl = isq ? 0.125f * 1.4426950408889634f : 1.0f;
             bf16_t* dst = isq ? Q + ((size_t)((b * 8 + head) * 2 + comp) * TLAT + t) * 64 : Kk + ((size_t)((b * 8 + head) * 2 + comp) * TKV + t) * 64;
 #pragma unroll
@@ -334,14 +386,14 @@
 };
 
 struct EpiGate0 {
-    bf16_t* Y; const bf16_t* mg;
+    bf16_t* mg;
     DI void operator()(int row, int cb, const f32x16& v, int hh) const {
 #pragma unroll
         for (int g = 0; g < 4; ++g) {
             const int col = cb + 8 * g + 4 * hh;
             const uint2 m = *(const uint2*)(mg + (size_t)row * 2048 + col);
             uint2 u; u.x = pk2(v[4 * g] * bflo(m.x), v[4 * g + 1] * bfhi(m.x)); u.y = pk2(v[4 * g + 2] * bflo(m.y), v[4 * g + 3] * bfhi(m.y));
-            *(uint2*)(Y + (size_t)row * 1024 + col) = u;
+            *(uint2*)(mg + (size_t)row * 2048 + col) = u;
         }
     }
 };
@@ -352,7 +404,7 @@
         for (int g = 0; g < 4; ++g) {
             const int col = cb + 8 * g + 4 * hh;
             const uint2 m = *(const uint2*)(mg + (size_t)row * 2048 + 1024 + col);
-            const uint2 pr = *(const uint2*)(Y + (size_t)row * 1024 + col);
+            const uint2 pr = *(const uint2*)(mg + (size_t)row * 2048 + col);
             uint2 u; u.x = pk2(bflo(pr.x) + v[4 * g] * bflo(m.x), bfhi(pr.x) + v[4 * g + 1] * bfhi(m.x));
             u.y = pk2(bflo(pr.y) + v[4 * g + 2] * bflo(m.y), bfhi(pr.y) + v[4 * g + 3] * bfhi(m.y));
             *(uint2*)(Y + (size_t)row * 1024 + col) = u;
@@ -376,22 +428,116 @@
 
 DI int kappa(int r) { return (r & ~12) | ((r & 4) << 1) | ((r & 8) >> 1); }
 
-DI float xhalf_max(float v) {
-    typedef unsigned u32x2 __attribute__((ext_vector_type(2)));
-    const unsigned u = __float_as_uint(v);
-    const u32x2 r = __builtin_amdgcn_permlane32_swap(u, u, false, false);
-    return fmaxf(__uint_as_float(r[0]), __uint_as_float(r[1]));
-}
-DI float xhalf_sum(float v) {
-    typedef unsigned u32x2 __attribute__((ext_vector_type(2)));
-    const unsigned u = __float_as_uint(v);
-    const u32x2 r = __builtin_amdgcn_permlane32_swap(u, u, false, false);
-    return __uint_as_float(r[0]) + __uint_as_float(r[1]);
-}
 DI float max16(const f32x16& s) {
     const float a = fmaxf(fmaxf(fmaxf(s[0], s[1]), fmaxf(s[2], s[3])), fmaxf(fmaxf(s[4], s[5]), fmaxf(s[6], s[7])));
     const float b = fmaxf(fmaxf(fmaxf(s[8], s[9]), fmaxf(s[10], s[11])), fmaxf(fmaxf(s[12], s[13]), fmaxf(s[14], s[15])));
     return fmaxf(a, b);
+}
+
+template <bool FAST>
+DI void attn_kloop(char* smem, char* sdst, const bf16_t* gk0, const bf16_t* gk1, const bf16_t* gv, int comp, int krow, int ksw, int vsw, int l31, int hh,
+                   const bf16x8 (&qf)[4], f32x16 (&O)[4], float& m, float& l) {
+#define ATT_STAGE(buf, kt_) do { _Pragma("unroll") for (int jj = 0; jj < 2; ++jj) { \
+            GLDS16(gk0 + (size_t)((kt_) * 128 + 64 * jj) * 64, sdst + (buf) * 65536 + jj * 8192); \
+            GLDS16(gk1 + (size_t)((kt_) * 128 + 64 * jj) * 64, sdst + (buf) * 65536 + 16384 + jj * 8192); } \
+            _Pragma("unroll") for (int jj = 0; jj < 4; ++jj) GLDS16(gv + (size_t)(32 * jj) * TKV + (kt_) * 128, sdst + (buf) * 65536 + 32768 + jj * 8192); } while (0)
+    ATT_STAGE(0, 0);
+    asm volatile("s_waitcnt vmcnt(0)" ::: "memory");
+    __syncthreads();
+    f32x16 sinit;
+#pragma unroll
+    for (int e = 0; e < 16; ++e) sinit[e] = FAST ? -m : 0.f;
+    constexpr int NKT = TKV / 128;
+    for (int kt = 0; kt < NKT; ++kt) {
+        const int cur = kt & 1;
+        if (kt + 1 < NKT) ATT_STAGE(cur ^ 1, kt + 1);
+        const char* sb = smem + cur * 65536;
+        const char* skc = sb + comp * 16384;
+        if (FAST) {
+            bf16x8 kf[4];
+#pragma unroll
+            for (int ks = 0; ks < 4; ++ks) kf[ks] = *(const bf16x8*)(skc + krow * 128 + (((2 * ks + hh) ^ ksw) << 4));
+            f32x16 Sn = MFMA32(kf[0], qf[0], sinit);
+            Sn = MFMA32(kf[1], qf[1], Sn); Sn = MFMA32(kf[2], qf[2], Sn); Sn = MFMA32(kf[3], qf[3], Sn);
+#pragma unroll
+            for (int sub = 0; sub < 4; ++sub) {
+                const f32x16 Sc = Sn;
+                bf16x8 va[4], vb[4];
+#pragma unroll
+                for (int dt = 0; dt < 4; ++dt) {
+                    const char* vr = sb + 32768 + (32 * dt + l31) * 256;
+                    va[dt] = *(const bf16x8*)(vr + (((4 * sub + hh) ^ vsw) << 4));
+                    vb[dt] = *(const bf16x8*)(vr + (((4 * sub + 2 + hh) ^ vsw) << 4));
+                }
+                if (sub < 3) {
+#pragma unroll
+                    for (int ks = 0; ks < 4; ++ks) kf[ks] = *(const bf16x8*)(skc + (32 * (sub + 1) + krow) * 128 + (((2 * ks + hh) ^ ksw) << 4));
+                }
+                __builtin_amdgcn_sched_barrier(0);
+                float pv[16];
+#pragma unroll
+                for (int e = 0; e < 16; ++e) { pv[e] = __builtin_amdgcn_exp2f(Sc[e]); l += pv[e]; }
+                typedef unsigned u32x4 __attribute__((ext_vector_type(4)));
+                const u32x4 ua = {pk2(pv[0], pv[1]), pk2(pv[2], pv[3]), pk2(pv[4], pv[5]), pk2(pv[6], pv[7])};
+                const u32x4 ub = {pk2(pv[8], pv[9]), pk2(pv[10], pv[11]), pk2(pv[12], pv[13]), pk2(pv[14], pv[15])};
+                const bf16x8 pb0 = __builtin_bit_cast(bf16x8, ua), pb1 = __builtin_bit_cast(bf16x8, ub);
+                if (sub < 3) {
+                    O[0] = MFMA32(va[0], pb0, O[0]); Sn = MFMA32(kf[0], qf[0], sinit);
+                    O[1] = MFMA32(va[1], pb0, O[1]); Sn = MFMA32(kf[1], qf[1], Sn);
+                    O[2] = MFMA32(va[2], pb0, O[2]); Sn = MFMA32(kf[2], qf[2], Sn);
+                    O[3] = MFMA32(va[3], pb0, O[3]); Sn = MFMA32(kf[3], qf[3], Sn);
+                } else {
+                    O[0] = MFMA32(va[0], pb0, O[0]); O[1] = MFMA32(va[1], pb0, O[1]); O[2] = MFMA32(va[2], pb0, O[2]); O[3] = MFMA32(va[3], pb0, O[3]);
+                }
+                O[0] = MFMA32(vb[0], pb1, O[0]); O[1] = MFMA32(vb[1], pb1, O[1]); O[2] = MFMA32(vb[2], pb1, O[2]); O[3] = MFMA32(vb[3], pb1, O[3]);
+            }
+        } else {
+        f32x16 S[4];
+#pragma unroll
+        for (int sub = 0; sub < 4; ++sub) {
+#pragma unroll
+            for (int ks = 0; ks < 4; ++ks) {
+                const bf16x8 kf = *(const bf16x8*)(skc + (32 * sub + krow) * 128 + (((2 * ks + hh) ^ ksw) << 4));
+                S[sub] = MFMA32(kf, qf[ks], ks == 0 ? sinit : S[sub]);
+            }
+        }
+        {
+            float mt = fmaxf(fmaxf(max16(S[0]), max16(S[1])), fmaxf(max16(S[2]), max16(S[3])));
+            mt = xhalf_max(mt);
+            if (__any(mt > m + 8.0f)) {
+                const float mn = fmaxf(m, mt);
+                const float al = __builtin_amdgcn_exp2f(m - mn);
+                l *= al;
+#pragma unroll
+                for (int d = 0; d < 4; ++d)
+#pragma unroll
+                    for (int e = 0; e < 16; ++e) O[d][e] *= al;
+                m = mn;
+            }
+        }
+#pragma unroll
+        for (int sub = 0; sub < 4; ++sub) {
+            float pv[16];
+#pragma unroll
+            for (int e = 0; e < 16; ++e) { pv[e] = __builtin_amdgcn_exp2f(S[sub][e] - m); l += pv[e]; }
+            typedef unsigned u32x4 __attribute__((ext_vector_type(4)));
+            const u32x4 ua = {pk2(pv[0], pv[1]), pk2(pv[2], pv[3]), pk2(pv[4], pv[5]), pk2(pv[6], pv[7])};
+            const u32x4 ub = {pk2(pv[8], pv[9]), pk2(pv[10], pv[11]), pk2(pv[12], pv[13]), pk2(pv[14], pv[15])};
+            const bf16x8 pb0 = __builtin_bit_cast(bf16x8, ua), pb1 = __builtin_bit_cast(bf16x8, ub);
+#pragma unroll
+            for (int dt = 0; dt < 4; ++dt) {
+                const char* vr = sb + 32768 + (32 * dt + l31) * 256;
+                const bf16x8 v0 = *(const bf16x8*)(vr + (((4 * sub + hh) ^ vsw) << 4));
+                const bf16x8 v1 = *(const bf16x8*)(vr + (((4 * sub + 2 + hh) ^ vsw) << 4));
+                O[dt] = MFMA32(v0, pb0, O[dt]);
+                O[dt] = MFMA32(v1, pb1, O[dt]);
+            }
+        }
+        }
+        asm volatile("s_waitcnt vmcnt(0)" ::: "memory");
+        __syncthreads();
+    }
+#undef ATT_STAGE
 }
 
 DI void phase_attn(const Params& p, char* smem) {
@@ -400,6 +546,7 @@
     const bf16_t* Q = (const bf16_t*)(p.ws + R_Q);
     const bf16_t* Kk = (const bf16_t*)(p.ws + R_K);
     const bf16_t* Vt = (const bf16_t*)(p.ws + R_VT);
+    const float* kmax = (const float*)(p.ws + OFF_KMAX);
     bf16_t* YDA = (bf16_t*)(p.ws + R_H);
     float d1 = 0.f, d2 = 0.f;
     for (int i = 0; i < 64; ++i) { d1 += p.lq1[i] * p.lk1[i]; d2 += p.lq2[i] * p.lk2[i]; }
@@ -417,74 +564,26 @@
         bf16x8 qf[4];
 #pragma unroll
         for (int ks = 0; ks < 4; ++ks) qf[ks] = *(const bf16x8*)(qp + ks * 16);
+        float qn = 0.f;
+#pragma unroll
+        for (int ks = 0; ks < 4; ++ks)
+#pragma unroll
+            for (int e = 0; e < 8; ++e) { const float qv = __uint_as_float(((unsigned)(unsigned short)qf[ks][e]) << 16); qn += qv * qv; }
+        qn = xhalf_sum(qn);
+        const float kb = sqrtf(kmax[(bh * 2 + comp) * 2] + kmax[(bh * 2 + comp) * 2 + 1]);
+        const float mb = sqrtf(qn) * kb * 1.01f + 1e-3f;
         const bf16_t* gk0 = Kk + ((size_t)(bh * 2 + 0) * TKV + krs) * 64 + kcs * 8;
         const bf16_t* gk1 = gk0 + (size_t)TKV * 64;
         const bf16_t* gv = Vt + ((size_t)bh * 128 + vrs) * TKV + vcs * 8;
-#define ATT_STAGE(buf, kt_) do { _Pragma("unroll") for (int jj = 0; jj < 2; ++jj) { \
-            GLDS16(gk0 + (size_t)((kt_) * 128 + 64 * jj) * 64, sdst + (buf) * 65536 + jj * 8192); \
-            GLDS16(gk1 + (size_t)((kt_) * 128 + 64 * jj) * 64, sdst + (buf) * 65536 + 16384 + jj * 8192); } \
-            _Pragma("unroll") for (int jj = 0; jj < 4; ++jj) GLDS16(gv + (size_t)(32 * jj) * TKV + (kt_) * 128, sdst + (buf) * 65536 + 32768 + jj * 8192); } while (0)
         f32x16 O[4];
 #pragma unroll
         for (int d = 0; d < 4; ++d)
 #pragma unroll
             for (int e = 0; e < 16; ++e) O[d][e] = 0.f;
-        float m = -INFINITY, l = 0.f;
-        __syncthreads();
-        ATT_STAGE(0, 0);
-        asm volatile("s_waitcnt vmcnt(0)" ::: "memory");
-        __syncthreads();
-        constexpr int NKT = TKV / 128;
-        for (int kt = 0; kt < NKT; ++kt) {
-            const int cur = kt & 1;
-            if (kt + 1 < NKT) ATT_STAGE(cur ^ 1, kt + 1);
-            const char* sb = smem + cur * 65536;
-            const char* skc = sb + comp * 16384;
-            f32x16 S[4];
-#pragma unroll
-            for (int sub = 0; sub < 4; ++sub) {
-#pragma unroll
-                for (int e = 0; e < 16; ++e) S[sub][e] = 0.f;
-#pragma unroll
-                for (int ks = 0; ks < 4; ++ks) {
-                    const bf16x8 kf = *(const bf16x8*)(skc + (32 * sub + krow) * 128 + (((2 * ks + hh) ^ ksw) << 4));
-                    S[sub] = MFMA32(kf, qf[ks], S[sub]);
-                }
-            }
-            float mt = fmaxf(fmaxf(max16(S[0]), max16(S[1])), fmaxf(max16(S[2]), max16(S[3])));
-            mt = xhalf_max(mt);
-            if (__any(mt > m + 8.0f)) {
-                const float mn = fmaxf(m, mt);
-                const float al = __builtin_amdgcn_exp2f(m - mn);
-                l *= al;
-#pragma unroll
-                for (int d = 0; d < 4; ++d)
-#pragma unroll
-                    for (int e = 0; e < 16; ++e) O[d][e] *= al;
-                m = mn;
-            }
-#pragma unroll
-            for (int sub = 0; sub < 4; ++sub) {
-                float pv[16];
-#pragma unroll
-                for (int e = 0; e < 16; ++e) { pv[e] = __builtin_amdgcn_exp2f(S[sub][e] - m); l += pv[e]; }
-                typedef unsigned u32x4 __attribute__((ext_vector_type(4)));
-                const u32x4 ua = {pk2(pv[0], pv[1]), pk2(pv[2], pv[3]), pk2(pv[4], pv[5]), pk2(pv[6], pv[7])};
-                const u32x4 ub = {pk2(pv[8], pv[9]), pk2(pv[10], pv[11]), pk2(pv[12], pv[13]), pk2(pv[14], pv[15])};
-                const bf16x8 pb0 = __builtin_bit_cast(bf16x8, ua), pb1 = __builtin_bit_cast(bf16x8, ub);
-#pragma unroll
-                for (int dt = 0; dt < 4; ++dt) {
-                    const char* vr = sb + 32768 + (32 * dt + l31) * 256;
-                    const bf16x8 v0 = *(const bf16x8*)(vr + (((4 * sub + hh) ^ vsw) << 4));
-                    const bf16x8 v1 = *(const bf16x8*)(vr + (((4 * sub + 2 + hh) ^ vsw) << 4));
-                    O[dt] = MFMA32(v0, pb0, O[dt]);
-                    O[dt] = MFMA32(v1, pb1, O[dt]);
-                }
-            }
-            asm volatile("s_waitcnt vmcnt(0)" ::: "memory");
-            __syncthreads();
-        }
-#undef ATT_STAGE
+        float m, l = 0.f;
+        const int slow = __syncthreads_or(!(mb <= 60.0f));
+        if (!slow) { m = mb; attn_kloop<true>(smem, sdst, gk0, gk1, gv, comp, krow, ksw, vsw, l31, hh, qf, O, m, l); }
+        else { m = -INFINITY; attn_kloop<false>(smem, sdst, gk0, gk1, gv, comp, krow, ksw, vsw, l31, hh, qf, O, m, l); }
         l = xhalf_sum(l);
         if (comp == 1) {
             const float i1 = lam / l;
@@ -560,7 +659,6 @@
 struct GlaRegs { uint2 k[2][2], q[2][2], bb[2][2], bl[2][2]; uint4 v[4]; };
 
 DI void phase_gla(const Params& p, char* smem) {
-    if (blockIdx.x >= 64) return;
     const int tid = get_tid(), lane = tid & 63, w = tid >> 6, l31 = lane & 31, hh = lane >> 5;
     const int unit = blockIdx.x, dir = unit & 1, bh = unit >> 1, b = bh >> 2, h = bh & 3;
     const bf16_t* gq = (const bf16_t*)(p.ws + R_GQ);
@@ -705,7 +803,11 @@
 #pragma unroll
         for (int kt = 0; kt < 4; ++kt)
 #pragma unroll
-            for (int e = 0; e < 16; ++e) S[kt][e] *= sD[32 * kt + (e & 3) + 8 * (e >> 2) + 4 * hh];
+            for (int g4 = 0; g4 < 4; ++g4) {
+                const f32x4 dd = *(const f32x4*)(sD + 32 * kt + 8 * g4 + 4 * hh);
+#pragma unroll
+                for (int jq = 0; jq < 4; ++jq) S[kt][4 * g4 + jq] *= dd[jq];
+            }
 #pragma unroll
         for (int s2 = 0; s2 < 4; ++s2) {
             const int c = 2 * s2 + hh;
@@ -802,52 +904,68 @@
     }
 }
 
+DI void gsync(unsigned* bar, unsigned& epoch) {
+    __syncthreads();
+    epoch += gridDim.x;
+    if (threadIdx.x == 0) {
+        __threadfence();
+        atomicAdd(bar, 1u);
+        while (__hip_atomic_load(bar, __ATOMIC_RELAXED, __HIP_MEMORY_SCOPE_AGENT) < epoch) __builtin_amdgcn_s_sleep(1);
+        __threadfence();
+    }
+    __syncthreads();
+}
+
 __global__ void __launch_bounds__(NT) fwd_megakernel(Params p) {
     __shared__ __attribute__((aligned(16))) char smem[131072];
     cg::grid_group grid = cg::this_grid();
     char* ws = p.ws;
+    unsigned* bar = (unsigned*)(ws + OFF_BAR);
+    unsigned epoch = 0;
     phase_prep(p, smem);
     grid.sync();
     phase_h(p, smem);
-    grid.sync();
+    gsync(bar, epoch);
     {
         EpiIn e; e.Q = (bf16_t*)(ws + R_Q); e.Kk = (bf16_t*)(ws + R_K); e.Vt = (bf16_t*)(ws + R_VT); e.gq = (bf16_t*)(ws + R_GQ); e.gk = (bf16_t*)(ws + R_GK);
-        e.gvT = (bf16_t*)(ws + R_GVT); e.sg = (bf16_t*)(ws + R_SG); e.mg = (bf16_t*)p.out; e.glow = (float*)(ws + OFF_GLOW); e.rope = (const float*)(ws + OFF_ROPE);
-        gemm_phase((const bf16_t*)(ws + R_H), 1024, (const bf16_t*)(ws + OFF_WIN), 1024, 1024, 264, 33, smem, e);
-    }
-    grid.sync();
+        e.gvT = (bf16_t*)(ws + R_GVT); e.sg = (bf16_t*)(ws + R_SG); e.mg = (bf16_t*)p.out; e.glow = (float*)(ws + OFF_GLOW); e.rope = (const float*)(ws + OFF_ROPE); e.kmax = (float*)(ws + OFF_KMAX);
+        gemm_phase_ex<true>((const bf16_t*)(ws + R_H), 1024, (const bf16_t*)(ws + OFF_WIN), 1024, 1024, 264, 33, smem, e, blockIdx.x, gridDim.x);
+    }
+    gsync(bar, epoch);
     phase_attn(p, smem);
-    grid.sync();
+    gsync(bar, epoch);
     phase_gate(p, smem);
-    grid.sync();
-    phase_gla(p, smem);
-    grid.sync();
+    gsync(bar, epoch);
+    if (blockIdx.x < 64) phase_gla(p, smem);
+    else {
+        EpiGate0 e0; e0.mg = (bf16_t*)p.out;
+        gemm_phase_ex<false>((const bf16_t*)(ws + R_H), 1024, (const bf16_t*)(ws + OFF_WDA), 1024, 1024, 256, 4, smem, e0, blockIdx.x - 64, gridDim.x - 64);
+    }
+    gsync(bar, epoch);
     phase_combine(p);
-    grid.sync();
+    gsync(bar, epoch);
     {
-        EpiGate0 e0; e0.Y = (bf16_t*)(ws + R_Y); e0.mg = (const bf16_t*)p.out;
-        gemm_phase((const bf16_t*)(ws + R_H), 1024, (const bf16_t*)(ws + OFF_WDA), 1024, 1024, 256, 4, smem, e0);
         EpiGate1 e1; e1.Y = (bf16_t*)(ws + R_Y); e1.mg = (const bf16_t*)p.out;
         gemm_phase((const bf16_t*)(ws + R_YGLA), 1024, (const bf16_t*)(ws + OFF_WGLA), 1024, 1024, 256, 4, smem, e1);
     }
-    grid.sync();
+    gsync(bar, epoch);
     {
         EpiStore<0> e; e.O = (bf16_t*)(ws + R_Y2); e.ldo = 1024;
         gemm_phase((const bf16_t*)(ws + R_Y), 1024, (const bf16_t*)(ws + OFF_WOUT), 1024, 1024, 256, 4, smem, e);
     }
-    grid.sync();
+    gsync(bar, epoch);
     phase_rows<0>(p, smem);
-    grid.sync();
+    gsync(bar, epoch);
     {
         EpiStore<1> e; e.O = (bf16_t*)(ws + R_U); e.ldo = 4096;
         gemm_phase((const bf16_t*)(ws + R_H2), 1024, (const bf16_t*)(ws + OFF_WFF1), 1024, 1024, 256, 16, smem, e);
     }
-    grid.sync();
+    gsync(bar, epoch);
     {
         EpiStore<0> e; e.O = (bf16_t*)(ws + R_Y3); e.ldo = 1024;
         gemm_phase((const bf16_t*)(ws + R_U), 4096, (const bf16_t*)(ws + OFF_WFF2), 4096, 4096, 256, 4, smem, e);
     }
-    grid.sync();
+    gsync(bar, epoch);
     phase_rows<1>(p, smem);
 }
 
@@ -868,6 +986,7 @@
     p.w_gate_up = in[8]; p.b_gate_up = in[9]; p.lq1 = in[10]; p.lk1 = in[11]; p.lq2 = in[12]; p.lk2 = in[13]; p.da_hn = in[14]; p.gla_hn = in[15];
     p.w_bda = in[16]; p.w_bgla = in[17]; p.w_out = in[18]; p.post_norm1 = in[19]; p.pre_norm2 = in[20]; p.w_ff1 = in[21]; p.w_ff2 = in[22]; p.post_norm2 = in[23];
     p.out = (float*)d_out; p.ws = (char*)d_ws;
+    hipMemsetAsync((char*)d_ws + OFF_BAR, 0, 256, stream);
     void* args[] = {&p};
     hipError_t e = hipLaunchCooperativeKernel((void*)fwd_megakernel, dim3(grid_blocks), dim3(NT), args, 0, stream);
     if (e != hipSuccess) fprintf(stderr, "cooperative launch failed: %s (grid %d)\n", hipGetErrorString(e), grid_blocks);
```
